# Performance work log

Hardware: AMD Instinct MI355X
Metric: run time of the kernel (lower is better)

## Reference

```python
"""Hybrid autoregressive decoder trunk, 2 layers, causal throughout.
Layer 0 (even): native sparse attention (compressed / selected / sliding-window branches, gated)
  in parallel with sliding-window GQA with per-head attention sinks; one combined input projection,
  head outputs concatenated into one output projection.
Layer 1 (odd): forgetting attention (FoX) in parallel with multi-head latent attention (MLA),
  same combined in/out projection scheme.
Every layer (macaron): x += 1/2 SwiGLU1(rms x); x += Mixer(rms x); x += 1/2 SwiGLU2(rms x).
Input x: (BATCH, SEQ, D_MODEL) float32. Output: (BATCH, SEQ, D_MODEL).
"""
import jax, jax.numpy as jnp
from jax import lax
import numpy as np

D_MODEL = 1024
BATCH = 2
SEQ = 8192
DEPTH = 2

HEAD_DIM = 64
BLOCK_Q = 128
ROPE_THETA = 10000.0
RMS_EPS = 1e-6
NEG_INF = -1e30
D_FF = 2816

NSA_HEADS = 8
NSA_KV_HEADS = 2
CMP_BLOCK = 32
CMP_STRIDE = 16
CMP_HIDDEN = 256
SLC_BLOCK = 64
N_SELECT = 16
NSA_WINDOW = 512
FORCE_SCORE = 1e9
SWA_HEADS = 8
SWA_KV_HEADS = 2
SWA_WINDOW = 128
FOX_HEADS = 8
MLA_HEADS = 8
MLA_Q_RANK = 256
MLA_KV_RANK = 128
MLA_NOPE_DIM = 64
MLA_ROPE_DIM = 32
MLA_V_DIM = 64

NSA_Q_COLS = NSA_HEADS * HEAD_DIM
NSA_KV_COLS = NSA_KV_HEADS * HEAD_DIM
NSA_GATE_COLS = 3 * NSA_HEADS
SWA_Q_COLS = SWA_HEADS * HEAD_DIM
SWA_KV_COLS = SWA_KV_HEADS * HEAD_DIM
EVEN_SPLITS = (NSA_Q_COLS,) + (NSA_KV_COLS,) * 6 + (NSA_GATE_COLS, SWA_Q_COLS, SWA_KV_COLS, SWA_KV_COLS)
EVEN_IN_COLS = sum(EVEN_SPLITS)
EVEN_OUT_COLS = NSA_Q_COLS + SWA_Q_COLS
FOX_COLS = FOX_HEADS * HEAD_DIM
ODD_SPLITS = (FOX_COLS, FOX_COLS, FOX_COLS, FOX_HEADS, MLA_Q_RANK, MLA_KV_RANK, MLA_ROPE_DIM)
ODD_IN_COLS = sum(ODD_SPLITS)
ODD_OUT_COLS = FOX_COLS + MLA_HEADS * MLA_V_DIM


def rms_norm(x, g):
    xf = x.astype(jnp.float32)
    y = xf * lax.rsqrt(jnp.mean(xf * xf, axis=-1, keepdims=True) + RMS_EPS)
    return (y * g.astype(jnp.float32)).astype(x.dtype)


def rope_tables(seq, dim):
    inv_freq = 1.0 / (ROPE_THETA ** (jnp.arange(0, dim, 2, dtype=jnp.float32) / dim))
    ang = jnp.arange(seq, dtype=jnp.float32)[:, None] * inv_freq[None, :]
    return jnp.cos(ang), jnp.sin(ang)


def apply_rope(t, cos, sin):
    half = t.shape[-1] // 2
    t1, t2 = t[..., :half], t[..., half:]
    c = cos.astype(t.dtype)
    s = sin.astype(t.dtype)
    return jnp.concatenate([t1 * c - t2 * s, t2 * c + t1 * s], axis=-1)


def rope_tail(t, cos, sin):
    return jnp.concatenate([t[..., :-MLA_ROPE_DIM], apply_rope(t[..., -MLA_ROPE_DIM:], cos, sin)], axis=-1)


def masked_softmax(logits, mask):
    logits = jnp.where(mask, logits, NEG_INF)
    m = jnp.max(logits, axis=-1, keepdims=True)
    e = jnp.where(mask, jnp.exp(logits - m), 0.0)
    return e / jnp.maximum(jnp.sum(e, axis=-1, keepdims=True), 1e-30)


def swiglu(h, w_gate, w_up, w_down):
    return (jax.nn.silu(h @ w_gate) * (h @ w_up)) @ w_down


def split_cols(t, sizes):
    return jnp.split(t, np.cumsum(sizes)[:-1].tolist(), axis=-1)


def to_heads(t, n):
    B, S, C = t.shape
    return t.reshape(B, S, n, C // n).transpose(0, 2, 1, 3)


def merge_heads(t):
    B, H, S, D = t.shape
    return t.transpose(0, 2, 1, 3).reshape(B, S, H * D)


def banded_attention(q, k, v, window, sinks=None):
    '''Causal sliding-window attention in banded query blocks.
    q: (B, Hk, G, S, D); k, v: (B, Hk, S, D). Key s is visible to query t iff t-window < s <= t.
    sinks: optional (Hk, G) per-head sink logits added to the softmax denominator.'''
    B, Hk, G, S, D = q.shape
    Q = BLOCK_Q
    nb = -(-window // Q)
    nq = S // Q
    pad = ((0, 0), (0, 0), (nb * Q, 0), (0, 0))
    kp = jnp.pad(k, pad).reshape(B, Hk, nq + nb, Q, D)
    vp = jnp.pad(v, pad).reshape(B, Hk, nq + nb, Q, v.shape[-1])
    kb = jnp.concatenate([kp[:, :, j:j + nq] for j in range(nb + 1)], axis=3)
    vb = jnp.concatenate([vp[:, :, j:j + nq] for j in range(nb + 1)], axis=3)
    qb = q.reshape(B, Hk, G, nq, Q, D)
    logits = jnp.einsum('bhgnqd,bhnkd->bhgnqk', qb, kb).astype(jnp.float32) * (D ** -0.5)
    blk = jnp.arange(nq)[:, None, None] * Q
    t = blk + jnp.arange(Q)[None, :, None]
    s = blk - nb * Q + jnp.arange((nb + 1) * Q)[None, None, :]
    mask = (s >= 0) & (s <= t) & (t - s < window)
    logits = jnp.where(mask, logits, NEG_INF)
    m = jnp.max(logits, axis=-1, keepdims=True)
    if sinks is not None:
        sk = sinks.astype(jnp.float32).reshape(1, Hk, G, 1, 1, 1)
        m = jnp.maximum(m, sk)
    e = jnp.where(mask, jnp.exp(logits - m), 0.0)
    denom = jnp.sum(e, axis=-1, keepdims=True)
    if sinks is not None:
        denom = denom + jnp.exp(sk - m)
    p = (e / denom).astype(v.dtype)
    o = jnp.einsum('bhgnqk,bhnkd->bhgnqd', p, vb)
    return o.reshape(B, Hk, G, S, v.shape[-1])


def compress_blocks(t, pos_emb, w1, w2):
    '''NSA compression: overlapping blocks of CMP_BLOCK tokens with stride CMP_STRIDE
    (CMP_BLOCK = 2 * CMP_STRIDE), intra-block position embedding, then a 2-layer MLP.
    t: (B, Hk, S, D) -> (B, Hk, S/CMP_STRIDE - 1, D).'''
    B, Hk, S, D = t.shape
    ch = t.reshape(B, Hk, S // CMP_STRIDE, CMP_STRIDE, D)
    blocks = jnp.concatenate([ch[:, :, :-1], ch[:, :, 1:]], axis=3) + pos_emb
    flat = blocks.reshape(B, Hk, blocks.shape[2], CMP_BLOCK * D)
    return jax.nn.silu(flat @ w1) @ w2


def nsa_compressed_selected(q_cmp, q_slc, k_cmp, v_cmp, k_slc, v_slc):
    '''Compressed-block branch and selected-block branch of NSA, swept over query blocks.
    q_cmp, q_slc: (B, Hk, G, S, D); k_cmp, v_cmp: (B, Hk, Nc, D); k_slc, v_slc: (B, Hk, S, D).
    Selection is shared by the G query heads of a KV group; the selected key blocks are gathered.'''
    B, Hk, G, S, D = q_cmp.shape
    Q = BLOCK_Q
    nq = S // Q
    nc = k_cmp.shape[2]
    ns = S // SLC_BLOCK
    n_sel = min(N_SELECT, ns)
    scale = D ** -0.5
    c_start = jnp.arange(nc)[:, None] * CMP_STRIDE
    s_start = jnp.arange(ns)[None, :] * SLC_BLOCK
    overlap = jnp.maximum(jnp.minimum(c_start + CMP_BLOCK, s_start + SLC_BLOCK) - jnp.maximum(c_start, s_start), 0).astype(jnp.float32)
    cmp_end = jnp.arange(nc) * CMP_STRIDE + CMP_BLOCK - 1
    k_blocks = k_slc.reshape(B, Hk, ns, SLC_BLOCK * D)
    v_blocks = v_slc.reshape(B, Hk, ns, SLC_BLOCK * D)
    b_idx = jnp.arange(B)[:, None, None]
    h_idx = jnp.arange(Hk)[None, :, None]
    blk_ids = jnp.arange(ns)
    n_keys = n_sel * SLC_BLOCK

    def one_block(args):
        n, qc, qs = args
        t = n * Q + jnp.arange(Q)
        lc = jnp.einsum('bhgqd,bhcd->bhgqc', qc, k_cmp).astype(jnp.float32) * scale
        pc = masked_softmax(lc, cmp_end[None, :] <= t[:, None])
        o_c = jnp.einsum('bhgqc,bhcd->bhgqd', pc.astype(v_cmp.dtype), v_cmp)
        imp = jnp.einsum('bhgqc,cs->bhqs', pc, overlap)
        cur = (t // SLC_BLOCK)[:, None]
        forced = (blk_ids == 0) | (blk_ids == cur) | (blk_ids == cur - 1)
        score = jnp.where(forced, FORCE_SCORE, jnp.where(blk_ids <= cur, imp, NEG_INF))
        _, idx = lax.top_k(score, n_sel)
        flat = idx.reshape(B, Hk, Q * n_sel)
        ks = k_blocks[b_idx, h_idx, flat].reshape(B, Hk, Q, n_keys, D)
        vs = v_blocks[b_idx, h_idx, flat].reshape(B, Hk, Q, n_keys, D)
        kpos = (idx[..., None] * SLC_BLOCK + jnp.arange(SLC_BLOCK)).reshape(B, Hk, Q, n_keys)
        ls = jnp.einsum('bhgqd,bhqkd->bhgqk', qs, ks).astype(jnp.float32) * scale
        ps = masked_softmax(ls, (kpos <= t[:, None])[:, :, None])
        o_s = jnp.einsum('bhgqk,bhqkd->bhgqd', ps.astype(vs.dtype), vs)
        return o_c, o_s

    def to_blocks(a):
        return jnp.moveaxis(a.reshape(B, Hk, G, nq, Q, D), 3, 0)

    def from_blocks(a):
        return jnp.moveaxis(a, 0, 3).reshape(B, Hk, G, S, D)

    o_c, o_s = lax.map(one_block, (jnp.arange(nq), to_blocks(q_cmp), to_blocks(q_slc)))
    return from_blocks(o_c), from_blocks(o_s)


def causal_block_attention(q, k, v, decay_cum=None):
    '''Dense causal softmax attention swept over 128-query blocks.
    q, k: (B, H, S, Dk); v: (B, H, S, Dv). decay_cum: optional (B, H, S) cumulative log forget
    gates; adds decay_cum[t] - decay_cum[s] to logit[t, s] (forgetting attention).'''
    B, H, S, Dk = q.shape
    Q = BLOCK_Q
    nq = S // Q
    scale = Dk ** -0.5
    key_pos = jnp.arange(S)
    qb = jnp.moveaxis(q.reshape(B, H, nq, Q, Dk), 2, 0)
    if decay_cum is None:
        xs = (jnp.arange(nq), qb)
    else:
        xs = (jnp.arange(nq), qb, jnp.moveaxis(decay_cum.reshape(B, H, nq, Q), 2, 0))

    def one_block(args):
        n, qi = args[0], args[1]
        t = n * Q + jnp.arange(Q)
        logits = jnp.einsum('bhqd,bhkd->bhqk', qi, k).astype(jnp.float32) * scale
        if decay_cum is not None:
            logits = logits + args[2][..., :, None] - decay_cum[:, :, None, :]
        p = masked_softmax(logits, key_pos[None, :] <= t[:, None])
        return jnp.einsum('bhqk,bhkd->bhqd', p.astype(v.dtype), v)

    o = lax.map(one_block, xs)
    return jnp.moveaxis(o, 0, 2).reshape(B, H, S, v.shape[-1])


def nsa_swa_mixer(h, w_in, nsa_gate_b, nsa_q_norm, nsa_kc_norm, nsa_ks_norm, nsa_kw_norm,
                  cmp_pos_k, cmp_pos_v, cmpk_w1, cmpk_w2, cmpv_w1, cmpv_w2,
                  swa_q_norm, swa_k_norm, swa_sinks, w_out):
    B, S, _ = h.shape
    (q_a, kc, vc, ks, vs, kw, vw, gate_logits, q_b, k_b, v_b) = split_cols(h @ w_in, EVEN_SPLITS)
    cos, sin = rope_tables(S, HEAD_DIM)
    ga = NSA_HEADS // NSA_KV_HEADS
    gb = SWA_HEADS // SWA_KV_HEADS
    qa = rms_norm(to_heads(q_a, NSA_HEADS), nsa_q_norm)
    qa_rot = apply_rope(qa, cos, sin)

    def grp(t):
        return t.reshape(B, NSA_KV_HEADS, ga, S, HEAD_DIM)

    k_cmp = rms_norm(compress_blocks(to_heads(kc, NSA_KV_HEADS), cmp_pos_k, cmpk_w1, cmpk_w2), nsa_kc_norm)
    v_cmp = compress_blocks(to_heads(vc, NSA_KV_HEADS), cmp_pos_v, cmpv_w1, cmpv_w2)
    k_slc = apply_rope(rms_norm(to_heads(ks, NSA_KV_HEADS), nsa_ks_norm), cos, sin)
    v_slc = to_heads(vs, NSA_KV_HEADS)
    k_win = apply_rope(rms_norm(to_heads(kw, NSA_KV_HEADS), nsa_kw_norm), cos, sin)
    v_win = to_heads(vw, NSA_KV_HEADS)
    o_cmp, o_slc = nsa_compressed_selected(grp(qa), grp(qa_rot), k_cmp, v_cmp, k_slc, v_slc)
    o_win = banded_attention(grp(qa_rot), k_win, v_win, NSA_WINDOW)
    gates = jax.nn.sigmoid(gate_logits + nsa_gate_b).reshape(B, S, NSA_HEADS, 3).transpose(0, 2, 1, 3)
    gates = gates.reshape(B, NSA_KV_HEADS, ga, S, 3)
    o_a = gates[..., 0:1] * o_cmp + gates[..., 1:2] * o_slc + gates[..., 2:3] * o_win
    o_a = o_a.reshape(B, NSA_HEADS, S, HEAD_DIM)
    qb = apply_rope(rms_norm(to_heads(q_b, SWA_HEADS), swa_q_norm), cos, sin)
    kb = apply_rope(rms_norm(to_heads(k_b, SWA_KV_HEADS), swa_k_norm), cos, sin)
    vb = to_heads(v_b, SWA_KV_HEADS)
    o_b = banded_attention(qb.reshape(B, SWA_KV_HEADS, gb, S, HEAD_DIM), kb, vb, SWA_WINDOW,
                           swa_sinks.reshape(SWA_KV_HEADS, gb))
    o_b = o_b.reshape(B, SWA_HEADS, S, HEAD_DIM)
    o = jnp.concatenate([merge_heads(o_a), merge_heads(o_b)], axis=-1)
    return o @ w_out


def fox_mla_mixer(h, w_in, fox_f_bias, fox_q_norm, fox_k_norm, mla_q_a_norm, mla_w_q_b,
                  mla_kv_a_norm, mla_w_kv_b, mla_q_norm, mla_k_norm, w_out):
    B, S, _ = h.shape
    q_c, k_c, v_c, f_c, c_q, c_kv, k_r = split_cols(h @ w_in, ODD_SPLITS)
    qf = rms_norm(to_heads(q_c, FOX_HEADS), fox_q_norm)
    kf = rms_norm(to_heads(k_c, FOX_HEADS), fox_k_norm)
    vf = to_heads(v_c, FOX_HEADS)
    log_f = jax.nn.log_sigmoid((f_c + fox_f_bias).astype(jnp.float32))
    decay_cum = jnp.cumsum(log_f, axis=1).transpose(0, 2, 1)
    o_fox = causal_block_attention(qf, kf, vf, decay_cum)
    qk_dim = MLA_NOPE_DIM + MLA_ROPE_DIM
    q = (rms_norm(c_q, mla_q_a_norm) @ mla_w_q_b).reshape(B, S, MLA_HEADS, qk_dim)
    kv = (rms_norm(c_kv, mla_kv_a_norm) @ mla_w_kv_b).reshape(B, S, MLA_HEADS, MLA_NOPE_DIM + MLA_V_DIM)
    k_nope, v_m = kv[..., :MLA_NOPE_DIM], kv[..., MLA_NOPE_DIM:]
    k_rope = jnp.broadcast_to(k_r[:, :, None, :], (B, S, MLA_HEADS, MLA_ROPE_DIM))
    k = jnp.concatenate([k_nope, k_rope], axis=-1)
    cos, sin = rope_tables(S, MLA_ROPE_DIM)
    q = rope_tail(rms_norm(q, mla_q_norm).transpose(0, 2, 1, 3), cos, sin)
    k = rope_tail(rms_norm(k, mla_k_norm).transpose(0, 2, 1, 3), cos, sin)
    o_mla = causal_block_attention(q, k, v_m.transpose(0, 2, 1, 3))
    o = jnp.concatenate([merge_heads(o_fox), merge_heads(o_mla)], axis=-1)
    return o @ w_out


def setup_inputs(seed: int = 0) -> dict:
    key = jax.random.key(seed)
    D, F, hd = D_MODEL, D_FF, HEAD_DIM

    def ffn(p):
        return [(p + 'norm', (D,), 'gain'), (p + 'w_gate', (D, F), 'w'),
                (p + 'w_up', (D, F), 'w'), (p + 'w_down', (F, D), 'w')]

    specs = [('x', (BATCH, SEQ, D), 'act')]
    specs += ffn('l0_ffn1_')
    specs += [('l0_mix_norm', (D,), 'gain'), ('l0_w_in', (D, EVEN_IN_COLS), 'w'),
              ('l0_nsa_gate_b', (NSA_GATE_COLS,), 'bias'),
              ('l0_nsa_q_norm', (hd,), 'gain'), ('l0_nsa_kc_norm', (hd,), 'gain'),
              ('l0_nsa_ks_norm', (hd,), 'gain'), ('l0_nsa_kw_norm', (hd,), 'gain'),
              ('l0_cmp_pos_k', (CMP_BLOCK, hd), 'bias'), ('l0_cmp_pos_v', (CMP_BLOCK, hd), 'bias'),
              ('l0_cmpk_w1', (CMP_BLOCK * hd, CMP_HIDDEN), 'w'), ('l0_cmpk_w2', (CMP_HIDDEN, hd), 'w'),
              ('l0_cmpv_w1', (CMP_BLOCK * hd, CMP_HIDDEN), 'w'), ('l0_cmpv_w2', (CMP_HIDDEN, hd), 'w'),
              ('l0_swa_q_norm', (hd,), 'gain'), ('l0_swa_k_norm', (hd,), 'gain'),
              ('l0_swa_sinks', (SWA_HEADS,), 'sink'), ('l0_w_out', (EVEN_OUT_COLS, D), 'w')]
    specs += ffn('l0_ffn2_')
    specs += ffn('l1_ffn1_')
    specs += [('l1_mix_norm', (D,), 'gain'), ('l1_w_in', (D, ODD_IN_COLS), 'w'),
              ('l1_fox_f_bias', (FOX_HEADS,), 'forget'),
              ('l1_fox_q_norm', (hd,), 'gain'), ('l1_fox_k_norm', (hd,), 'gain'),
              ('l1_mla_q_a_norm', (MLA_Q_RANK,), 'gain'),
              ('l1_mla_w_q_b', (MLA_Q_RANK, MLA_HEADS * (MLA_NOPE_DIM + MLA_ROPE_DIM)), 'w'),
              ('l1_mla_kv_a_norm', (MLA_KV_RANK,), 'gain'),
              ('l1_mla_w_kv_b', (MLA_KV_RANK, MLA_HEADS * (MLA_NOPE_DIM + MLA_V_DIM)), 'w'),
              ('l1_mla_q_norm', (MLA_NOPE_DIM + MLA_ROPE_DIM,), 'gain'),
              ('l1_mla_k_norm', (MLA_NOPE_DIM + MLA_ROPE_DIM,), 'gain'),
              ('l1_w_out', (ODD_OUT_COLS, D), 'w')]
    specs += ffn('l1_ffn2_')
    keys = jax.random.split(key, len(specs))
    out = {}
    for k, (name, shape, kind) in zip(keys, specs):
        if kind == 'act':
            val = jax.random.normal(k, shape, jnp.float32)
        elif kind == 'w':
            val = jax.random.normal(k, shape, jnp.float32) * (shape[0] ** -0.5)
        elif kind == 'gain':
            val = 1.0 + 0.02 * jax.random.normal(k, shape, jnp.float32)
        elif kind == 'bias':
            val = 0.02 * jax.random.normal(k, shape, jnp.float32)
        elif kind == 'sink':
            val = 0.5 * jax.random.normal(k, shape, jnp.float32)
        else:
            val = jax.random.uniform(k, shape, jnp.float32, minval=1.0, maxval=4.0)
        out[name] = val
    return out


def reference(x,
              l0_ffn1_norm, l0_ffn1_w_gate, l0_ffn1_w_up, l0_ffn1_w_down,
              l0_mix_norm, l0_w_in, l0_nsa_gate_b,
              l0_nsa_q_norm, l0_nsa_kc_norm, l0_nsa_ks_norm, l0_nsa_kw_norm,
              l0_cmp_pos_k, l0_cmp_pos_v, l0_cmpk_w1, l0_cmpk_w2, l0_cmpv_w1, l0_cmpv_w2,
              l0_swa_q_norm, l0_swa_k_norm, l0_swa_sinks, l0_w_out,
              l0_ffn2_norm, l0_ffn2_w_gate, l0_ffn2_w_up, l0_ffn2_w_down,
              l1_ffn1_norm, l1_ffn1_w_gate, l1_ffn1_w_up, l1_ffn1_w_down,
              l1_mix_norm, l1_w_in, l1_fox_f_bias, l1_fox_q_norm, l1_fox_k_norm,
              l1_mla_q_a_norm, l1_mla_w_q_b, l1_mla_kv_a_norm, l1_mla_w_kv_b,
              l1_mla_q_norm, l1_mla_k_norm, l1_w_out,
              l1_ffn2_norm, l1_ffn2_w_gate, l1_ffn2_w_up, l1_ffn2_w_down):
    ffn1 = [(l0_ffn1_norm, l0_ffn1_w_gate, l0_ffn1_w_up, l0_ffn1_w_down),
            (l1_ffn1_norm, l1_ffn1_w_gate, l1_ffn1_w_up, l1_ffn1_w_down)]
    ffn2 = [(l0_ffn2_norm, l0_ffn2_w_gate, l0_ffn2_w_up, l0_ffn2_w_down),
            (l1_ffn2_norm, l1_ffn2_w_gate, l1_ffn2_w_up, l1_ffn2_w_down)]
    mix_norms = [l0_mix_norm, l1_mix_norm]
    mix_params = [
        (l0_w_in, l0_nsa_gate_b, l0_nsa_q_norm, l0_nsa_kc_norm, l0_nsa_ks_norm, l0_nsa_kw_norm,
         l0_cmp_pos_k, l0_cmp_pos_v, l0_cmpk_w1, l0_cmpk_w2, l0_cmpv_w1, l0_cmpv_w2,
         l0_swa_q_norm, l0_swa_k_norm, l0_swa_sinks, l0_w_out),
        (l1_w_in, l1_fox_f_bias, l1_fox_q_norm, l1_fox_k_norm, l1_mla_q_a_norm, l1_mla_w_q_b,
         l1_mla_kv_a_norm, l1_mla_w_kv_b, l1_mla_q_norm, l1_mla_k_norm, l1_w_out)]
    mix_fns = (nsa_swa_mixer, fox_mla_mixer)
    for l in range(DEPTH):
        n1, g1, u1, d1 = ffn1[l]
        x = x + 0.5 * swiglu(rms_norm(x, n1), g1, u1, d1)
        x = x + mix_fns[l % 2](rms_norm(x, mix_norms[l]), *mix_params[l])
        n2, g2, u2, d2 = ffn2[l]
        x = x + 0.5 * swiglu(rms_norm(x, n2), g2, u2, d2)
    return x
```

## Files before the change

### kernel.hip

```cpp
#include <hip/hip_runtime.h>
#include <hip/hip_cooperative_groups.h>
#include <cstdio>
#include <cstdint>
namespace cg = cooperative_groups;

#define GAS __attribute__((address_space(1)))
#define LAS __attribute__((address_space(3)))
typedef unsigned short bf16;
typedef unsigned v4u __attribute__((ext_vector_type(4)));
typedef unsigned v2u __attribute__((ext_vector_type(2)));
typedef float f32x4 __attribute__((ext_vector_type(4)));
typedef float f32x2 __attribute__((ext_vector_type(2)));
typedef short bf16x8 __attribute__((ext_vector_type(8)));
typedef __bf16 bf16x2_t __attribute__((ext_vector_type(2)));

constexpr int NTOK = 16384, SEQ = 8192, DM = 1024, FF = 2816;
constexpr float EPS = 1e-6f;
constexpr float LOG2E = 1.4426950408889634f;
constexpr float C2_64 = 0.125f * LOG2E;
constexpr float C2_96 = 0.10206207261596575f * LOG2E;
constexpr int NWAVES = 8;

constexpr size_t MiB = 1u << 20, KiB = 1u << 10;
constexpr size_t OFF_CTL = 0, CTL_BYTES = 64 * KiB;
constexpr size_t OFF_SSQ = 1 * MiB;
constexpr size_t OFF_ROPE64C = 2 * MiB, OFF_ROPE64S = 3 * MiB;
constexpr size_t OFF_ROPE32C = 4 * MiB, OFF_ROPE32S = 4 * MiB + 512 * KiB;
constexpr size_t OFF_GATES = 5 * MiB;
constexpr size_t OFF_CBIAS = 6 * MiB + 512 * KiB;
constexpr size_t OFF_SSQCQ = 7 * MiB, OFF_SSQCKV = 7 * MiB + 256 * KiB;
constexpr size_t OFF_SSQKR = 6 * MiB + 768 * KiB;
constexpr size_t OFF_DC2 = 7 * MiB + 512 * KiB;
constexpr size_t OFF_FRAW = 8 * MiB;
constexpr size_t OFF_KR = 8 * MiB + 512 * KiB;
constexpr size_t OFF_WG = 9 * MiB + 512 * KiB;
constexpr size_t OFF_W2K = OFF_WG + 64 * KiB, OFF_W2V = OFF_W2K + 32 * KiB;
constexpr size_t OFF_KCMP = 10 * MiB, OFF_VCMP = 10 * MiB + 256 * KiB;
constexpr size_t OFF_HID = 11 * MiB;
constexpr size_t OFF_WGU = 13 * MiB;
constexpr size_t OFF_WD = 57 * MiB;
constexpr size_t SZ_WGU = 11 * MiB, SZ_WD = 5 * MiB + 512 * KiB;
constexpr size_t OFF_WIN0 = 79 * MiB, OFF_WIN1 = 83 * MiB, OFF_WOUT0 = 87 * MiB, OFF_WOUT1 = 89 * MiB;
constexpr size_t OFF_WQB = 91 * MiB, OFF_WKVB = 91 * MiB + 512 * KiB;
constexpr size_t OFF_W1K = 92 * MiB, OFF_W1V = 93 * MiB;
constexpr size_t OFF_XBA = 94 * MiB, OFF_ACTA = 126 * MiB;
constexpr size_t OFF_XBB = 126 * MiB, OFF_ACTB = 158 * MiB;
constexpr size_t OFF_QO = 126 * MiB;
constexpr size_t OFF_QC = 158 * MiB;
constexpr size_t OFF_OACC = 208 * MiB;
constexpr size_t OFF_KV8 = 174 * MiB;
constexpr size_t SZ_KV = 4 * MiB;
constexpr size_t OFF_QF = 126 * MiB;
constexpr size_t OFF_KF = 146 * MiB;
constexpr size_t OFF_VF = 166 * MiB;
constexpr size_t OFF_QM = 182 * MiB;
constexpr size_t OFF_VM = 206 * MiB;
constexpr size_t OFF_KM = 222 * MiB;
constexpr size_t OFF_CQ = 13 * MiB;
constexpr size_t OFF_CKV = 24 * MiB;
constexpr size_t OFF_O1 = 13 * MiB;
constexpr size_t OFF_QAUG = 246 * MiB;
constexpr size_t WS_END = 256 * MiB;

__device__ __forceinline__ unsigned f2bf(float f) { unsigned u = __builtin_bit_cast(unsigned, f); return (u + 0x7fffu + ((u >> 16) & 1u)) >> 16; }
__device__ __forceinline__ unsigned pk2(float lo, float hi) { f32x2 v = {lo, hi}; bf16x2_t b = __builtin_convertvector(v, bf16x2_t); return __builtin_bit_cast(unsigned, b); }
__device__ __forceinline__ float bflo(unsigned w) { return __builtin_bit_cast(float, w << 16); }
__device__ __forceinline__ float bfhi(unsigned w) { return __builtin_bit_cast(float, w & 0xffff0000u); }
__device__ __forceinline__ float bf2f(bf16 h) { return __builtin_bit_cast(float, (unsigned)h << 16); }
__device__ __forceinline__ float ex2(float x) { return __builtin_amdgcn_exp2f(x); }
__device__ __forceinline__ float rsq(float x) { return __builtin_amdgcn_rsqf(x); }
#define LDS_WAIT() asm volatile("s_waitcnt lgkmcnt(0)" ::: "memory")
#define VM_WAIT() asm volatile("s_waitcnt vmcnt(0)" ::: "memory")

template <int DQK> __device__ __forceinline__ size_t ktile_off(int t, int c) { return (size_t)(t >> 6) * (64 * DQK) + c * 512 + (t & 63) * 8; }
__device__ __forceinline__ size_t vtile_off(int t, int d) { return (size_t)(t >> 6) * 4096 + (d >> 5) * 2048 + (t & 63) * 32 + (d & 31); }
namespace pg8 {
constexpr int BM = 256, BK = 64, HALF = 128, HTB = HALF * BK * 2, STAGE_BYTES = 8 * HTB, NXCD = 8, WGM = 8;
__device__ __forceinline__ int lds_byte(int r, int c) { const int st = (r >> 4) * 2 + (c >> 5), rr = r & 15, cc = c & 31, ob = rr * 64 + cc * 2; return st * 1024 + (ob ^ (((ob >> 9) & 1) << 5)); }
__device__ __forceinline__ void stage_rc(int b, int& R, int& C) { const int st = b / 1024, sb = b % 1024, swz = sb ^ (((sb >> 9) & 1) << 5); R = (st >> 1) * 16 + swz / 64; C = (st & 1) * 32 + (swz % 64) / 2; }
__device__ __forceinline__ int perm32(int rho) { const int n = rho >> 4, i = rho & 15; return 8 * (i >> 2) + 4 * n + (i & 3); }
struct Unit { int pm, pn; };
struct StaticOrder {
    int nM, nN, nwg, G, c;
    __device__ __forceinline__ void init(int M, int N, int G_, int c_) { nM = M / BM; nN = N / BM; nwg = nM * nN; G = G_; c = c_; }
    __device__ __forceinline__ bool next(int i, Unit& u) const {
        const int L = i * G + c; if (L >= nwg) return false;
        int wgid = L; { const int q = nwg / NXCD, r = nwg % NXCD, xcd = wgid % NXCD, off = wgid / NXCD; wgid = (xcd < r ? xcd * (q + 1) : r * (q + 1) + (xcd - r) * q) + off; }
        const int nig = WGM * nN, gid = wgid / nig, fm = gid * WGM, gsz = (nM - fm) < WGM ? (nM - fm) : WGM;
        u.pm = fm + ((wgid % nig) % gsz); u.pn = (wgid % nig) / gsz; return true;
    }
};
}

typedef const float* fptr_t;
typedef LAS fptr_t* InTab;
enum { EPI_GATEUP = 0, EPI_RESID = 1, EPI_L0IN = 2, EPI_L1IN = 3, EPI_QB = 4, EPI_KVB = 5, EPI_CMP1 = 6 };
struct GemmDesc {
    const bf16* A; const bf16* Bt; int M, N, K, lda;
    int ep;
    float* out;
    InTab in;
    unsigned char* ws;
};

__device__ __forceinline__ float row_rstd16(const GAS float* ssq, int r, float inv_n) {
    const f32x4 a = *(const GAS f32x4*)(ssq + (size_t)r * 4);
    return rsq(((a[0] + a[1]) + (a[2] + a[3])) * inv_n + EPS);
}
__device__ __forceinline__ float row_rstd4(const GAS float* ssq, int r, float inv_n) {
    const f32x4 a = *(const GAS f32x4*)(ssq + (size_t)r * 4);
    return rsq(((a[0] + a[1]) + (a[2] + a[3])) * inv_n + EPS);
}
__device__ __forceinline__ float silu_f(float g) { return g * __builtin_amdgcn_rcpf(1.0f + ex2(-g * LOG2E)); }
__device__ __forceinline__ v4u pack8(const f32x4 a, const f32x4 b) { v4u w; w.x = pk2(a[0], a[1]); w.y = pk2(a[2], a[3]); w.z = pk2(b[0], b[1]); w.w = pk2(b[2], b[3]); return w; }

__device__ __forceinline__ void head_norm_rope(f32x4 (&v)[2][2], f32x4 (&w)[2][2], int mode, const GAS float* gain, const GAS float* cosT, const GAS float* sinT, int t, int fq) {
    if (mode == 0) return;
    float ss = 0.f;
#pragma unroll
    for (int bj = 0; bj < 2; ++bj)
#pragma unroll
        for (int n = 0; n < 2; ++n) ss += (v[bj][n][0] * v[bj][n][0] + v[bj][n][1] * v[bj][n][1]) + (v[bj][n][2] * v[bj][n][2] + v[bj][n][3] * v[bj][n][3]);
    ss += __shfl_xor(ss, 16); ss += __shfl_xor(ss, 32);
    const float r = rsq(ss * (1.0f / 64.0f) + EPS);
#pragma unroll
    for (int bj = 0; bj < 2; ++bj)
#pragma unroll
        for (int n = 0; n < 2; ++n) { const f32x4 g = *(const GAS f32x4*)(gain + 32 * bj + 8 * fq + 4 * n); v[bj][n] = v[bj][n] * r * g; }
    if (mode == 2) {
#pragma unroll
        for (int n = 0; n < 2; ++n) {
            const f32x4 c = *(const GAS f32x4*)(cosT + (size_t)t * 32 + 8 * fq + 4 * n), s = *(const GAS f32x4*)(sinT + (size_t)t * 32 + 8 * fq + 4 * n);
            w[0][n] = v[0][n] * c - v[1][n] * s; w[1][n] = v[1][n] * c + v[0][n] * s;
        }
    }
}

template <int EPI> __device__ __forceinline__ void gemm_epilogue(const GemmDesc& g_, const f32x4 (&acc)[2][2][4][2], const pg8::Unit& u, int wr, int wc, int fr, int fq) {
    asm volatile("" : "+v"(fr), "+v"(fq));
    GemmDesc g = g_;
    { unsigned long long w_ = (unsigned long long)g.ws; asm volatile("" : "+s"(w_)); g.ws = (unsigned char*)w_; }
    { unsigned t_ = (unsigned)(uintptr_t)g.in; asm volatile("" : "+s"(t_)); g.in = (InTab)(uintptr_t)t_; }
    const int rbase = u.pm * 256 + wr * 64 + fr;
    if constexpr (EPI == EPI_GATEUP) {
        const int col0 = u.pn * 128 + wc * 32 + 8 * fq;
#pragma unroll
        for (int ai = 0; ai < 2; ++ai)
#pragma unroll
            for (int m = 0; m < 4; ++m) {
                const int r = rbase + ai * 128 + m * 16; const float rs = row_rstd16((const GAS float*)(g.ws + OFF_SSQ), r, 1.0f / 1024.0f);
                const float k1 = -rs * LOG2E, rs2 = rs * rs;
                f32x4 a[2];
#pragma unroll
                for (int n = 0; n < 2; ++n) { const f32x4 ga = acc[ai][0][m][n], ua = acc[ai][1][m][n]; const f32x4 x = ga * k1, gu = ga * ua;
                    const f32x4 rc = {__builtin_amdgcn_rcpf(1.0f + ex2(x[0])), __builtin_amdgcn_rcpf(1.0f + ex2(x[1])), __builtin_amdgcn_rcpf(1.0f + ex2(x[2])), __builtin_amdgcn_rcpf(1.0f + ex2(x[3]))};
                    a[n] = gu * (rc * rs2); }
                *(GAS v4u*)((GAS bf16*)(g.ws + ((g.ep & 1) ? OFF_ACTB : OFF_ACTA)) + (size_t)r * FF + col0) = pack8(a[0], a[1]);
            }
    } else if constexpr (EPI == EPI_RESID) {
        const GAS float* xin32 = (const GAS float*)g.in[0]; GAS float* xout = (GAS float*)g.out;
        const GAS bf16* xsrc = (const GAS bf16*)(g.ws + ((g.ep & 16) ? OFF_XBB : OFF_XBA)); GAS bf16* xb = (GAS bf16*)(g.ws + ((g.ep & 2) ? OFF_XBB : OFF_XBA)); GAS float* ssq_out = (GAS float*)(g.ws + OFF_SSQ);
        const float alpha = (g.ep & 4) ? 1.0f : 0.5f; const bool first = (g.ep & 1) != 0, last = (g.ep & 32) != 0;
        LAS float* red = (LAS float*)((LAS unsigned char*)g.in - 1024 + 2048);
#pragma unroll
        for (int ai = 0; ai < 2; ++ai)
#pragma unroll
            for (int m = 0; m < 4; ++m) {
                const int r = rbase + ai * 128 + m * 16; float ss = 0.f;
#pragma unroll
                for (int bj = 0; bj < 2; ++bj)
#pragma unroll
                    for (int n = 0; n < 2; ++n) {
                        const size_t off = (size_t)r * DM + u.pn * 256 + bj * 128 + wc * 32 + n * 16 + 4 * fq;
                        f32x4 xo;
                        if (first) xo = *(const GAS f32x4*)(xin32 + off);
                        else { const v2u w = *(const GAS v2u*)(xsrc + off); xo = (f32x4){bflo(w.x), bfhi(w.x), bflo(w.y), bfhi(w.y)}; }
                        const f32x4 xn = xo + acc[ai][bj][m][n] * alpha;
                        if (last) *(GAS f32x4*)(xout + off) = xn;
                        else { v2u w; w.x = pk2(xn[0], xn[1]); w.y = pk2(xn[2], xn[3]); *(GAS v2u*)(xb + off) = w;
                            const f32x4 xq = {bflo(w.x), bfhi(w.x), bflo(w.y), bfhi(w.y)};
                            ss += (xq[0] * xq[0] + xq[1] * xq[1]) + (xq[2] * xq[2] + xq[3] * xq[3]); }
                    }
                ss += __shfl_xor(ss, 16); ss += __shfl_xor(ss, 32);
                if (!last && fq == 0) red[(wr * 128 + ai * 64 + m * 16 + fr) * 4 + wc] = ss;
            }
        if (!last) {
            asm volatile("s_waitcnt lgkmcnt(0)\n\ts_barrier" ::: "memory");
            const int tid_ = wr * 256 + wc * 64 + (fq * 16 + fr);
            if (tid_ < 256) { const int rr = tid_; const int wr2 = rr >> 7, rem = rr & 127, ai2 = rem >> 6, m2 = (rem >> 4) & 3, fr2 = rem & 15;
                const f32x4 p = *(const LAS f32x4*)(red + rr * 4);
                ssq_out[(size_t)(u.pm * 256 + wr2 * 64 + ai2 * 128 + m2 * 16 + fr2) * 4 + u.pn] = (p[0] + p[1]) + (p[2] + p[3]); }
            asm volatile("s_waitcnt lgkmcnt(0)\n\ts_barrier" ::: "memory");
        }
    } else if constexpr (EPI == EPI_L0IN) {
        const int pn = u.pn, hh = wc; int mode; const GAS float* gain = nullptr; GAS bf16* dst; GAS bf16* dst2 = nullptr; int tokmajor, pitch, colofs, isv_ = 0; float sc = 1.f;
        GAS unsigned char* ws = (GAS unsigned char*)g.ws;
        if (pn < 2) { mode = 2; gain = (const GAS float*)g.in[8]; dst = (GAS bf16*)(ws + OFF_QO); dst2 = (GAS bf16*)(ws + OFF_QC); tokmajor = 1; pitch = 1024; colofs = (pn * 4 + hh) * 64; sc = C2_64; }
        else if (pn < 4) { mode = 2; gain = (const GAS float*)g.in[18]; dst = (GAS bf16*)(ws + OFF_QO); tokmajor = 1; pitch = 1024; colofs = 512 + ((pn - 2) * 4 + hh) * 64; sc = C2_64; }
        else { const int isv = hh >> 1, hk = hh & 1; const int tens = (pn - 4) * 2 + isv; isv_ = isv;
            dst = (GAS bf16*)(ws + OFF_KV8 + (size_t)tens * SZ_KV) + (size_t)hk * SEQ * 64; tokmajor = 0; pitch = 64; colofs = 0;
            if (isv || pn == 4) mode = 0; else { mode = 2; gain = (const GAS float*)((pn == 5) ? g.in[10] : (pn == 6) ? g.in[11] : g.in[19]); } }
        const GAS float* cosT = (const GAS float*)(ws + OFF_ROPE64C); const GAS float* sinT = (const GAS float*)(ws + OFF_ROPE64S);
#pragma unroll
        for (int ai = 0; ai < 2; ++ai)
#pragma unroll
            for (int m = 0; m < 4; ++m) {
                const int r = rbase + ai * 128 + m * 16; const float rs = row_rstd16((const GAS float*)(g.ws + OFF_SSQ), r, 1.0f / 1024.0f);
                const int t = r & (SEQ - 1), b = r >> 13;
                f32x4 v[2][2], w[2][2];
#pragma unroll
                for (int bj = 0; bj < 2; ++bj)
#pragma unroll
                    for (int n = 0; n < 2; ++n) v[bj][n] = acc[ai][bj][m][n] * rs;
                head_norm_rope(v, w, mode, gain, cosT, sinT, t, fq);
                GAS bf16 *plo, *phi;
                if (tokmajor) { plo = dst + (size_t)r * pitch + colofs + 8 * fq; phi = plo + 32; }
                else if (pn == 4) { plo = dst + ((size_t)b * 2 * SEQ + t) * 64 + 8 * fq; phi = plo + 32; }
                else if (isv_) { GAS bf16* sl = dst + (size_t)b * 2 * SEQ * 64; plo = sl + vtile_off(t, 8 * fq); phi = sl + vtile_off(t, 32 + 8 * fq); }
                else { GAS bf16* sl = dst + (size_t)b * 2 * SEQ * 64; plo = sl + ktile_off<64>(t, fq); phi = sl + ktile_off<64>(t, 4 + fq); }
                if (mode == 2) {
                    *(GAS v4u*)(plo) = pack8(w[0][0] * sc, w[0][1] * sc); *(GAS v4u*)(phi) = pack8(w[1][0] * sc, w[1][1] * sc);
                    if (dst2) { GAS bf16* rp2 = dst2 + (size_t)r * 512 + colofs; *(GAS v4u*)(rp2 + 8 * fq) = pack8(v[0][0] * sc, v[0][1] * sc); *(GAS v4u*)(rp2 + 32 + 8 * fq) = pack8(v[1][0] * sc, v[1][1] * sc); }
                } else {
                    *(GAS v4u*)(plo) = pack8(v[0][0], v[0][1]); *(GAS v4u*)(phi) = pack8(v[1][0], v[1][1]);
                }
            }
    } else if constexpr (EPI == EPI_L1IN) {
        const int pn = u.pn; GAS unsigned char* ws = (GAS unsigned char*)g.ws;
        if (pn < 6) {
            const int hh = wc, h = (pn & 1) * 4 + hh; const int which = pn >> 1;
            const GAS float* gain = (const GAS float*)(which == 0 ? g.in[33] : g.in[34]); const int mode = which == 2 ? 0 : 1; const float sc = which == 0 ? C2_64 : 1.f;
#pragma unroll
            for (int ai = 0; ai < 2; ++ai)
#pragma unroll
                for (int m = 0; m < 4; ++m) {
                    const int r = rbase + ai * 128 + m * 16; const float rs = row_rstd16((const GAS float*)(g.ws + OFF_SSQ), r, 1.0f / 1024.0f);
                    const int t = r & (SEQ - 1), b = r >> 13;
                    f32x4 v[2][2], w[2][2];
#pragma unroll
                    for (int bj = 0; bj < 2; ++bj)
#pragma unroll
                        for (int n = 0; n < 2; ++n) v[bj][n] = acc[ai][bj][m][n] * rs;
                    head_norm_rope(v, w, mode, gain, nullptr, nullptr, t, fq);
                    GAS bf16 *plo, *phi;
                    if (which == 0) { plo = (GAS bf16*)(ws + OFF_QF) + ((size_t)r * 8 + h) * 80 + 8 * fq; phi = plo + 32; }
                    else if (which == 1) { GAS bf16* sl = (GAS bf16*)(ws + OFF_KF) + ((size_t)b * 8 + h) * SEQ * 80; plo = sl + ktile_off<80>(t, fq); phi = sl + ktile_off<80>(t, 4 + fq); }
                    else { GAS bf16* sl = (GAS bf16*)(ws + OFF_VF) + ((size_t)b * 8 + h) * SEQ * 64; plo = sl + vtile_off(t, 8 * fq); phi = sl + vtile_off(t, 32 + 8 * fq); }
                    *(GAS v4u*)(plo) = pack8(v[0][0] * sc, v[0][1] * sc); *(GAS v4u*)(phi) = pack8(v[1][0] * sc, v[1][1] * sc);
                }
        } else {
#pragma unroll
            for (int ai = 0; ai < 2; ++ai)
#pragma unroll
                for (int m = 0; m < 4; ++m) {
                    const int r = rbase + ai * 128 + m * 16; const float rs = row_rstd16((const GAS float*)(g.ws + OFF_SSQ), r, 1.0f / 1024.0f);
                    f32x4 v[2][2];
#pragma unroll
                    for (int bj = 0; bj < 2; ++bj)
#pragma unroll
                        for (int n = 0; n < 2; ++n) v[bj][n] = acc[ai][bj][m][n] * rs;
                    float s0 = 0.f, s1 = 0.f;
#pragma unroll
                    for (int n = 0; n < 2; ++n) { s0 += (v[0][n][0] * v[0][n][0] + v[0][n][1] * v[0][n][1]) + (v[0][n][2] * v[0][n][2] + v[0][n][3] * v[0][n][3]);
                                                  s1 += (v[1][n][0] * v[1][n][0] + v[1][n][1] * v[1][n][1]) + (v[1][n][2] * v[1][n][2] + v[1][n][3] * v[1][n][3]); }
                    if (pn == 6) {
                        GAS bf16* rowp = (GAS bf16*)(ws + OFF_CQ) + (size_t)r * 256 + wc * 32 + 8 * fq;
                        *(GAS v4u*)(rowp) = pack8(v[0][0], v[0][1]); *(GAS v4u*)(rowp + 128) = pack8(v[1][0], v[1][1]);
                        float ss = s0 + s1; ss += __shfl_xor(ss, 16); ss += __shfl_xor(ss, 32);
                        if (fq == 0) ((GAS float*)(ws + OFF_SSQCQ))[(size_t)r * 4 + wc] = ss;
                    } else {
                        GAS bf16* rowp = (GAS bf16*)(ws + OFF_CKV) + (size_t)r * 128 + wc * 32 + 8 * fq;
                        *(GAS v4u*)(rowp) = pack8(v[0][0], v[0][1]);
                        float ss = s0; ss += __shfl_xor(ss, 16); ss += __shfl_xor(ss, 32);
                        if (fq == 0) ((GAS float*)(ws + OFF_SSQCKV))[(size_t)r * 4 + wc] = ss;
                        if (wc == 0) { *(GAS v4u*)((GAS bf16*)(ws + OFF_KR) + (size_t)r * 32 + 8 * fq) = pack8(v[1][0], v[1][1]);
                            float sr = s1; sr += __shfl_xor(sr, 16); sr += __shfl_xor(sr, 32); if (fq == 0) ((GAS float*)(ws + OFF_SSQKR))[r] = sr; }
                        if (wc == 1 && fq == 0) { GAS float* fp = (GAS float*)(ws + OFF_FRAW) + (size_t)(r >> 13) * 8 * SEQ + (r & (SEQ - 1));
#pragma unroll
                            for (int hh2 = 0; hh2 < 4; ++hh2) { fp[(size_t)hh2 * SEQ] = v[1][0][hh2]; fp[(size_t)(4 + hh2) * SEQ] = v[1][1][hh2]; } }
                    }
                }
        }
    } else if constexpr (EPI == EPI_QB) {
        GAS unsigned char* ws = (GAS unsigned char*)g.ws;
#pragma unroll
        for (int ai = 0; ai < 2; ++ai)
#pragma unroll
            for (int m = 0; m < 4; ++m) {
                const int r = rbase + ai * 128 + m * 16; const float rs = row_rstd4((const GAS float*)(ws + OFF_SSQCQ), r, 1.0f / 256.0f);
                GAS bf16* rowp = (GAS bf16*)(ws + OFF_QM) + (size_t)r * 768 + u.pn * 256 + wc * 32 + 8 * fq;
                *(GAS v4u*)(rowp) = pack8(acc[ai][0][m][0] * rs, acc[ai][0][m][1] * rs); *(GAS v4u*)(rowp + 128) = pack8(acc[ai][1][m][0] * rs, acc[ai][1][m][1] * rs);
            }
    } else if constexpr (EPI == EPI_KVB) {
        GAS unsigned char* ws = (GAS unsigned char*)g.ws; const int h = u.pn * 2 + (wc & 1); const bool isv = wc >= 2;
        const GAS float* gk = (const GAS float*)g.in[40]; const GAS float* c32 = (const GAS float*)(ws + OFF_ROPE32C); const GAS float* s32 = (const GAS float*)(ws + OFF_ROPE32S);
#pragma unroll
        for (int ai = 0; ai < 2; ++ai)
#pragma unroll
            for (int m = 0; m < 4; ++m) {
                const int r = rbase + ai * 128 + m * 16; const float rs = row_rstd4((const GAS float*)(ws + OFF_SSQCKV), r, 1.0f / 128.0f);
                const int t = r & (SEQ - 1), b = r >> 13;
                f32x4 v[2][2];
#pragma unroll
                for (int bj = 0; bj < 2; ++bj)
#pragma unroll
                    for (int n = 0; n < 2; ++n) v[bj][n] = acc[ai][bj][m][n] * rs;
                if (isv) {
                    GAS bf16* sl = (GAS bf16*)(ws + OFF_VM) + ((size_t)b * 8 + h) * SEQ * 64;
                    *(GAS v4u*)(sl + vtile_off(t, 8 * fq)) = pack8(v[0][0], v[0][1]); *(GAS v4u*)(sl + vtile_off(t, 32 + 8 * fq)) = pack8(v[1][0], v[1][1]);
                } else {
                    float ss = 0.f;
#pragma unroll
                    for (int bj = 0; bj < 2; ++bj)
#pragma unroll
                        for (int n = 0; n < 2; ++n) ss += (v[bj][n][0] * v[bj][n][0] + v[bj][n][1] * v[bj][n][1]) + (v[bj][n][2] * v[bj][n][2] + v[bj][n][3] * v[bj][n][3]);
                    ss += __shfl_xor(ss, 16); ss += __shfl_xor(ss, 32);
                    const float rn = rsq((ss + ((const GAS float*)(ws + OFF_SSQKR))[r]) * (1.0f / 96.0f) + EPS);
                    GAS bf16* sl = (GAS bf16*)(ws + OFF_KM) + ((size_t)b * 8 + h) * SEQ * 96;
#pragma unroll
                    for (int bj = 0; bj < 2; ++bj) { const f32x4 g0 = *(const GAS f32x4*)(gk + 32 * bj + 8 * fq), g1 = *(const GAS f32x4*)(gk + 32 * bj + 8 * fq + 4);
                        *(GAS v4u*)(sl + ktile_off<96>(t, 4 * bj + fq)) = pack8(v[bj][0] * rn * g0, v[bj][1] * rn * g1); }
                    if (fq < 2) {
                        const GAS bf16* kr = (const GAS bf16*)(ws + OFF_KR) + (size_t)r * 32; const v4u wa = *(const GAS v4u*)(kr + 8 * fq), wb = *(const GAS v4u*)(kr + 16 + 8 * fq);
                        const f32x4 a0 = {bflo(wa.x), bfhi(wa.x), bflo(wa.y), bfhi(wa.y)}, a1 = {bflo(wa.z), bfhi(wa.z), bflo(wa.w), bfhi(wa.w)};
                        const f32x4 b0 = {bflo(wb.x), bfhi(wb.x), bflo(wb.y), bfhi(wb.y)}, b1 = {bflo(wb.z), bfhi(wb.z), bflo(wb.w), bfhi(wb.w)};
                        const f32x4 ga0 = *(const GAS f32x4*)(gk + 64 + 8 * fq), ga1 = *(const GAS f32x4*)(gk + 68 + 8 * fq), gb0 = *(const GAS f32x4*)(gk + 80 + 8 * fq), gb1 = *(const GAS f32x4*)(gk + 84 + 8 * fq);
                        const f32x4 c0 = *(const GAS f32x4*)(c32 + (size_t)t * 16 + 8 * fq), c1 = *(const GAS f32x4*)(c32 + (size_t)t * 16 + 8 * fq + 4), s0 = *(const GAS f32x4*)(s32 + (size_t)t * 16 + 8 * fq), s1 = *(const GAS f32x4*)(s32 + (size_t)t * 16 + 8 * fq + 4);
                        const f32x4 xa0 = a0 * rn * ga0, xa1 = a1 * rn * ga1, xb0 = b0 * rn * gb0, xb1 = b1 * rn * gb1;
                        *(GAS v4u*)(sl + ktile_off<96>(t, 8 + fq)) = pack8(xa0 * c0 - xb0 * s0, xa1 * c1 - xb1 * s1);
                        *(GAS v4u*)(sl + ktile_off<96>(t, 10 + fq)) = pack8(xb0 * c0 + xa0 * s0, xb1 * c1 + xa1 * s1);
                    }
                }
            }
    } else {
        const GAS float* bias = (const GAS float*)(g.ws + OFF_CBIAS) + g.ep * 256; GAS bf16* o0 = (GAS bf16*)(g.ws + OFF_HID) + (size_t)g.ep * 2048 * 256;
#pragma unroll
        for (int bj = 0; bj < 2; ++bj) {
            const int col0 = bj * 128 + wc * 32 + 8 * fq; const f32x4 b0 = *(const GAS f32x4*)(bias + col0), b1 = *(const GAS f32x4*)(bias + col0 + 4);
#pragma unroll
            for (int ai = 0; ai < 2; ++ai)
#pragma unroll
                for (int m = 0; m < 4; ++m) {
                    const int r = rbase + ai * 128 + m * 16; const f32x4 x0 = acc[ai][bj][m][0] + b0, x1 = acc[ai][bj][m][1] + b1;
                    const f32x4 y0 = {silu_f(x0[0]), silu_f(x0[1]), silu_f(x0[2]), silu_f(x0[3])}, y1 = {silu_f(x1[0]), silu_f(x1[1]), silu_f(x1[2]), silu_f(x1[3])};
                    *(GAS v4u*)(o0 + (size_t)r * 256 + col0) = pack8(y0, y1);
                }
        }
    }
}

template <int EPI> __device__ __forceinline__ void gemm_phase(LAS unsigned char* lds, const GemmDesc& g, int G, int cblk) {
    constexpr bool PERM = (EPI != EPI_RESID);
    using namespace pg8;
    int tid = threadIdx.x; asm volatile("" : "+v"(tid));
    const int wid = __builtin_amdgcn_readfirstlane(tid >> 6), lane = tid & 63, wr = wid >> 2, wc = wid & 3, fr = lane & 15, fq = lane >> 4;
    const int K = g.K, nt = K / BK, lda = g.lda;
    StaticOrder S; S.init(g.M, g.N, G, cblk);
    unsigned voffA[2], voffB[2];
#pragma unroll
    for (int i = 0; i < 2; ++i) { int R, C; stage_rc(tid * 16 + i * 8192, R, C); const int Rb = PERM ? ((R & ~31) + perm32(R & 31)) : R;
        voffA[i] = (unsigned)(R * lda + C) * 2u; voffB[i] = (unsigned)(Rb * K + C) * 2u; }
    const size_t kstep = (size_t)(BK * 2);
    const size_t hstepA = (size_t)HALF * lda * 2, hstepB = (size_t)HALF * K * 2;
    const size_t tstepA = 2 * hstepA, tstepB = 2 * hstepB;
    const unsigned ldsw = (unsigned)wid * 1024u;
    const int aoff = lds_byte(wr * 64 + fr, fq * 8), boff = lds_byte(wc * 32 + fr, fq * 8);
#define PG8_SA(b, h) (((b) * 2 + (h)) * HTB)
#define PG8_SB(b, h) ((4 + (b) * 2 + (h)) * HTB)
#define PG8_STAGE(bufoff, gbase, voff) do { _Pragma("unroll") for (int _i = 0; _i < 2; ++_i) \
        __builtin_amdgcn_global_load_lds((const unsigned*)((const char*)(gbase) + (voff)[_i]), (LAS unsigned*)(lds + (bufoff) + ldsw + _i * 8192), 16, 0, 0); } while (0)
#define PG8_LDA(dst, b, h) do { _Pragma("unroll") for (int m = 0; m < 4; ++m) _Pragma("unroll") for (int k = 0; k < 2; ++k) dst[m][k] = *(const LAS bf16x8*)(lds + PG8_SA(b, h) + aoff + m * 2048 + k * 1024); } while (0)
#define PG8_LDB(dst, b, h) do { _Pragma("unroll") for (int n = 0; n < 2; ++n) _Pragma("unroll") for (int k = 0; k < 2; ++k) dst[n][k] = *(const LAS bf16x8*)(lds + PG8_SB(b, h) + boff + n * 2048 + k * 1024); } while (0)
#define PG8_MMA(ai, bj, At, Bt) do { __builtin_amdgcn_s_setprio(1); _Pragma("unroll") for (int m = 0; m < 4; ++m) _Pragma("unroll") for (int n = 0; n < 2; ++n) _Pragma("unroll") for (int k = 0; k < 2; ++k) \
        acc[ai][bj][m][n] = __builtin_amdgcn_mfma_f32_16x16x32_bf16(Bt[n][k], At[m][k], acc[ai][bj][m][n], 0, 0, 0); __builtin_amdgcn_s_setprio(0); } while (0)
#define PG8_WAIT_V(n) asm volatile("s_waitcnt vmcnt(" #n ")" ::: "memory")
#define PG8_WAIT_L(n) asm volatile("s_waitcnt lgkmcnt(" #n ")" ::: "memory")
#define PG8_BAR __builtin_amdgcn_s_barrier()
#define PG8_SCHED __builtin_amdgcn_sched_barrier(0)
    Unit cur, nxt; int ui = 0;
    if (!S.next(0, cur)) return;
    f32x4 acc[2][2][4][2];
#pragma unroll
    for (int a = 0; a < 2; ++a)
#pragma unroll
        for (int b = 0; b < 2; ++b)
#pragma unroll
            for (int m = 0; m < 4; ++m)
#pragma unroll
                for (int n = 0; n < 2; ++n) acc[a][b][m][n] = (f32x4){0.f, 0.f, 0.f, 0.f};
    bf16x8 At[4][2], B0[2][2], B1[2][2];
    const char* cA = (const char*)g.A + (size_t)cur.pm * tstepA; const char* cB = (const char*)g.Bt + (size_t)cur.pn * tstepB;
    PG8_STAGE(PG8_SB(0, 0), cB, voffB); PG8_STAGE(PG8_SB(0, 1), cB + hstepB, voffB); PG8_STAGE(PG8_SA(0, 0), cA, voffA); PG8_STAGE(PG8_SA(0, 1), cA + hstepA, voffA);
    if (wr == 1) PG8_BAR;
    PG8_WAIT_V(2); PG8_BAR;
    PG8_STAGE(PG8_SB(1, 0), cB + kstep, voffB); PG8_STAGE(PG8_SA(1, 0), cA + kstep, voffA); PG8_STAGE(PG8_SB(1, 1), cB + hstepB + kstep, voffB);
    PG8_WAIT_V(6); PG8_BAR;
    for (;;) {
        const bool has_next = S.next(ui + 1, nxt);
        const char* nA = has_next ? (const char*)g.A + (size_t)nxt.pm * tstepA : cA; const char* nB = has_next ? (const char*)g.Bt + (size_t)nxt.pn * tstepB : cB;
        for (int t = 0; t < nt; t += 2) {
            const bool last = (t == nt - 2);
            const char* a1 = cA + (size_t)(t + 1) * kstep;
            const char* a2 = last ? nA : cA + (size_t)(t + 2) * kstep; const char* b2 = last ? nB : cB + (size_t)(t + 2) * kstep;
            const char* a3 = a2 + kstep; const char* b3 = b2 + kstep;
            PG8_LDB(B0, 0, 0); PG8_LDB(B1, 0, 1); PG8_SCHED; PG8_LDA(At, 0, 0); PG8_STAGE(PG8_SA(1, 1), a1 + hstepA, voffA);
            PG8_WAIT_V(8); PG8_WAIT_L(0); PG8_BAR; PG8_MMA(0, 0, At, B0); PG8_MMA(0, 1, At, B1); PG8_BAR; PG8_SCHED;
            PG8_LDA(At, 0, 1); PG8_STAGE(PG8_SB(0, 0), b2, voffB); PG8_STAGE(PG8_SB(0, 1), b2 + hstepB, voffB); PG8_STAGE(PG8_SA(0, 0), a2, voffA);
            PG8_WAIT_V(8); PG8_WAIT_L(0); PG8_BAR; PG8_MMA(1, 0, At, B0); PG8_MMA(1, 1, At, B1); PG8_BAR; PG8_SCHED;
            PG8_LDB(B0, 1, 0); PG8_LDB(B1, 1, 1); PG8_SCHED; PG8_LDA(At, 1, 0); PG8_STAGE(PG8_SA(0, 1), a2 + hstepA, voffA);
            PG8_WAIT_V(8); PG8_WAIT_L(0); PG8_BAR; PG8_MMA(0, 0, At, B0); PG8_MMA(0, 1, At, B1); PG8_BAR; PG8_SCHED;
            PG8_LDA(At, 1, 1); PG8_STAGE(PG8_SB(1, 0), b3, voffB); PG8_STAGE(PG8_SB(1, 1), b3 + hstepB, voffB); PG8_STAGE(PG8_SA(1, 0), a3, voffA);
            PG8_WAIT_V(8); PG8_WAIT_L(0); PG8_BAR; PG8_MMA(1, 0, At, B0); PG8_MMA(1, 1, At, B1); PG8_BAR; PG8_SCHED;
        }
        if (wr == 0) PG8_BAR;
        gemm_epilogue<EPI>(g, acc, cur, wr, wc, fr, fq);
        if (!has_next) break;
#pragma unroll
        for (int a = 0; a < 2; ++a)
#pragma unroll
            for (int b = 0; b < 2; ++b)
#pragma unroll
                for (int m = 0; m < 4; ++m)
#pragma unroll
                    for (int n = 0; n < 2; ++n) acc[a][b][m][n] = (f32x4){0.f, 0.f, 0.f, 0.f};
        cur = nxt; cA = nA; cB = nB; ++ui;
        if (wr == 1) PG8_BAR;
    }
    PG8_WAIT_V(0);
    PG8_BAR;
#undef PG8_SA
#undef PG8_SB
#undef PG8_STAGE
#undef PG8_LDA
#undef PG8_LDB
#undef PG8_MMA
#undef PG8_WAIT_V
#undef PG8_WAIT_L
#undef PG8_BAR
#undef PG8_SCHED
}

#define XB_TMO      128
#define XB_XCNT(j)  (256  + 64 * (j))
#define XB_XSUB(j)  (1280 + 64 * (j))
#define XB_XGEN(j)  (2304 + 64 * (j))
#define XB_TOP      3328
#define XB_TOPGEN   3392
#define XCD_BAR_WORDS 3456
#define XB_SPIN_CAP (1u << 23)
__device__ __forceinline__ unsigned xb_ld(unsigned* p)              { return __hip_atomic_load(p, __ATOMIC_RELAXED, __HIP_MEMORY_SCOPE_AGENT); }
__device__ __forceinline__ unsigned xb_add(unsigned* p, unsigned v) { return __hip_atomic_fetch_add(p, v, __ATOMIC_RELAXED, __HIP_MEMORY_SCOPE_AGENT); }
__device__ __forceinline__ unsigned xb_xcc_id() { return (unsigned)__builtin_amdgcn_s_getreg((3 << 11) | 20) & 0xFu; }
#define XB_SPIN(cond, bar) do { unsigned _sp = 0; while (cond) { __builtin_amdgcn_s_sleep(1); \
    if ((++_sp & 255u) == 0u) { if (xb_ld(&(bar)[XB_TMO])) break; if (_sp > XB_SPIN_CAP) { atomicAdd(&(bar)[XB_TMO], 1u); break; } } } } while (0)
struct XcdBarrier { unsigned* bar; unsigned x; volatile LAS unsigned* st; };
__device__ __forceinline__ XcdBarrier xcd_barrier_post(unsigned* bar, volatile LAS unsigned* st) {
    XcdBarrier b; b.bar = bar; b.x = xb_xcc_id(); b.st = st;
    if (threadIdx.x == 0) st[2] = xb_add(&bar[XB_XCNT(b.x)], 1u);
    return b;
}
__device__ __forceinline__ void xcd_barrier_complete(unsigned* bar, unsigned x, unsigned& nloc, unsigned& nx) {
    const unsigned G = gridDim.x * gridDim.y * gridDim.z;
    unsigned sum, cnt, mine, sp = 0u;
    for (;;) {
        sum = 0u; cnt = 0u; mine = 0u;
#pragma unroll
        for (unsigned j = 0; j < 16; ++j) { const unsigned c = xb_ld(&bar[XB_XCNT(j)]); sum += c; cnt += (c > 0u) ? 1u : 0u; mine = (j == x) ? c : mine; }
        if (sum == G) break;
        __builtin_amdgcn_s_sleep(1);
        if ((++sp & 255u) == 0u) { if (xb_ld(&bar[XB_TMO])) break; if (sp > XB_SPIN_CAP) { atomicAdd(&bar[XB_TMO], 1u); break; } }
    }
    nloc = mine > 0u ? mine : 1u; nx = cnt > 0u ? cnt : 1u;
}
__device__ __forceinline__ void xcd_barrier(const XcdBarrier& b, bool global = true) {
    asm volatile("s_waitcnt vmcnt(0)" ::: "memory");
    __syncthreads();
    if (threadIdx.x == 0) {
        unsigned* bar = b.bar;
        __builtin_amdgcn_s_waitcnt(0);
        unsigned nloc = b.st[0], nx = b.st[1];
        if (nloc == 0u) { xcd_barrier_complete(bar, b.x, nloc, nx); b.st[0] = nloc; b.st[1] = nx; }
        const unsigned old = xb_add(&bar[XB_XSUB(b.x)], 1u);
        const unsigned gen = old / nloc;
        if (!global) {
            if (old + 1u == (gen + 1u) * nloc) xb_add(&bar[XB_XGEN(b.x)], 1u);
            else XB_SPIN(xb_ld(&bar[XB_XGEN(b.x)]) == gen, bar);
            __builtin_amdgcn_fence(__ATOMIC_ACQUIRE, "agent");
            asm volatile("s_waitcnt vmcnt(0)" ::: "memory");
        } else if (old + 1u == (gen + 1u) * nloc) {
            __builtin_amdgcn_fence(__ATOMIC_RELEASE, "agent");
            asm volatile("s_waitcnt vmcnt(0)" ::: "memory");
            const unsigned og = xb_add(&bar[XB_TOP], 1u);
            const unsigned tg = og / nx;
            if (og + 1u == (tg + 1u) * nx) xb_add(&bar[XB_TOPGEN], 1u);
            else XB_SPIN(xb_ld(&bar[XB_TOPGEN]) == tg, bar);
            __builtin_amdgcn_fence(__ATOMIC_ACQUIRE, "agent");
            xb_add(&bar[XB_XGEN(b.x)], 1u);
            asm volatile("s_waitcnt vmcnt(0)" ::: "memory");
        } else {
            XB_SPIN(xb_ld(&bar[XB_XGEN(b.x)]) == gen, bar);
            __builtin_amdgcn_fence(__ATOMIC_ACQUIRE, "agent");
            asm volatile("s_waitcnt vmcnt(0)" ::: "memory");
        }
    }
    __syncthreads();
}

struct Frame {
    LAS unsigned char* lds; int tid, lane, wave, vcu, G;
    InTab in; float* out; unsigned char* ws;
};

__device__ __forceinline__ float wave_sum(float v) {
#pragma unroll
    for (int o = 1; o < 64; o <<= 1) v += __shfl_xor(v, o);
    return v;
}

enum { MAP_IDENT = 0, MAP_L0IN = 1, MAP_L1IN = 2, MAP_GATE0 = 3, MAP_GU = 4, MAP_KVB = 5 };
__device__ __forceinline__ int map_src(int kind, int n, int nsrc) {
    if (kind == MAP_IDENT) return n < nsrc ? n : -1;
    if (kind == MAP_GATE0) return n < 24 ? 1280 + n : -1;
    if (kind == MAP_GU) { const int tile = n >> 8, w = n & 127; return tile * 128 + w; }
    const int pn = n >> 8, slot = n & 255;
    const int hh = (slot >> 5) & 3, d = 32 * (slot >> 7) + (slot & 31), L = pn * 256 + hh * 64 + d;
    if (kind == MAP_KVB) return (2 * pn + (hh & 1)) * 128 + (hh >> 1) * 64 + d;
    if (kind == MAP_L0IN) {
        if (L < 512) return L;
        if (L < 1024) return 1304 + (L - 512);
        if (L < 1792) return 512 + (L - 1024);
        return 1816 + (L - 1792);
    }
    if (pn < 6) return L;
    if (pn == 6) return 1544 + slot;
    if (slot < 128) return 1800 + slot;
    if (slot < 160) return 1928 + (slot - 128);
    if (slot < 168) return 1536 + (slot - 160);
    return -1;
}
struct WDesc { const float* src; const float* src2; int K, nsrc, ndst; bf16* dst; const float* gain; int kind; };
__device__ __forceinline__ void conv_load(const WDesc& w, int item, int lane, f32x4 (&v)[8], float (&g)[8]) {
    const int nblk = w.ndst / 32, kb = item / nblk, nb = item % nblk, k0 = 64 * kb, n0 = 32 * nb;
    const int nq = 4 * (lane & 7), kr = lane >> 3; const int sc = map_src(w.kind, n0 + nq, w.nsrc);
    const float* src = (w.kind == MAP_GU && (n0 & 128)) ? w.src2 : w.src;
#pragma unroll
    for (int i = 0; i < 8; ++i) { const int kk = 8 * i + kr; v[i] = (f32x4){0.f, 0.f, 0.f, 0.f}; if (sc >= 0) v[i] = *(const f32x4*)(src + (size_t)(k0 + kk) * w.nsrc + sc); }
#pragma unroll
    for (int i = 0; i < 8; ++i) { g[i] = 1.f; if (w.gain) g[i] = w.gain[k0 + 8 * i + kr]; }
}
__device__ __forceinline__ void conv_finish(const WDesc& w, LAS float* scr, int item, int lane, const f32x4 (&v)[8], const float (&g)[8]) {
    const int nblk = w.ndst / 32, kb = item / nblk, nb = item % nblk, k0 = 64 * kb, n0 = 32 * nb;
    const int nq = 4 * (lane & 7), kr = lane >> 3;
#pragma unroll
    for (int i = 0; i < 8; ++i) { const int kk = 8 * i + kr; const float gsc = g[i];
        LAS float* d = scr + kk * 33 + nq; d[0] = v[i][0] * gsc; d[1] = v[i][1] * gsc; d[2] = v[i][2] * gsc; d[3] = v[i][3] * gsc; }
    LDS_WAIT(); asm volatile("" ::: "memory");
    const int c = lane & 7;
#pragma unroll
    for (int j = 0; j < 4; ++j) { const int nn = (lane >> 3) + 8 * j; const LAS float* s = scr + (8 * c) * 33 + nn;
        v4u o; o.x = pk2(s[0 * 33], s[1 * 33]); o.y = pk2(s[2 * 33], s[3 * 33]); o.z = pk2(s[4 * 33], s[5 * 33]); o.w = pk2(s[6 * 33], s[7 * 33]);
        *(v4u*)(w.dst + (size_t)(n0 + nn) * w.K + k0 + 8 * c) = o; }
    LDS_WAIT(); asm volatile("" ::: "memory");
}
constexpr int NMAT = 19;
__device__ __forceinline__ WDesc get_wdesc(const Frame& F, int id) {
    WDesc w; w.src2 = nullptr; w.gain = nullptr; w.kind = MAP_IDENT;
    InTab in = F.in; unsigned char* ws = F.ws;
    if (id < 4) { const int nb = id == 0 ? 1 : id == 1 ? 22 : id == 2 ? 26 : 42;
        w.src = in[nb + 1]; w.src2 = in[nb + 2]; w.gain = in[nb]; w.K = 1024; w.nsrc = FF; w.ndst = 2 * FF; w.dst = (bf16*)(ws + OFF_WGU + id * SZ_WGU); w.kind = MAP_GU; }
    else if (id < 8) { const int f = id - 4; const int nb = f == 0 ? 1 : f == 1 ? 22 : f == 2 ? 26 : 42;
        w.src = in[nb + 3]; w.K = FF; w.nsrc = 1024; w.ndst = 1024; w.dst = (bf16*)(ws + OFF_WD + f * SZ_WD); }
    else if (id == 8) { w.src = in[6]; w.gain = in[5]; w.K = 1024; w.nsrc = 2072; w.ndst = 2048; w.dst = (bf16*)(ws + OFF_WIN0); w.kind = MAP_L0IN; }
    else if (id == 9) { w.src = in[6]; w.gain = in[5]; w.K = 1024; w.nsrc = 2072; w.ndst = 32; w.dst = (bf16*)(ws + OFF_WG); w.kind = MAP_GATE0; }
    else if (id == 10) { w.src = in[21]; w.K = 1024; w.nsrc = 1024; w.ndst = 1024; w.dst = (bf16*)(ws + OFF_WOUT0); }
    else if (id == 11) { w.src = in[31]; w.gain = in[30]; w.K = 1024; w.nsrc = 1960; w.ndst = 2048; w.dst = (bf16*)(ws + OFF_WIN1); w.kind = MAP_L1IN; }
    else if (id == 12) { w.src = in[41]; w.K = 1024; w.nsrc = 1024; w.ndst = 1024; w.dst = (bf16*)(ws + OFF_WOUT1); }
    else if (id == 13) { w.src = in[36]; w.gain = in[35]; w.K = 256; w.nsrc = 768; w.ndst = 768; w.dst = (bf16*)(ws + OFF_WQB); }
    else if (id == 14) { w.src = in[38]; w.gain = in[37]; w.K = 128; w.nsrc = 1024; w.ndst = 1024; w.dst = (bf16*)(ws + OFF_WKVB); w.kind = MAP_KVB; }
    else if (id == 15) { w.src = in[14]; w.K = 2048; w.nsrc = 256; w.ndst = 256; w.dst = (bf16*)(ws + OFF_W1K); }
    else if (id == 16) { w.src = in[16]; w.K = 2048; w.nsrc = 256; w.ndst = 256; w.dst = (bf16*)(ws + OFF_W1V); }
    else if (id == 17) { w.src = in[15]; w.K = 256; w.nsrc = 64; w.ndst = 64; w.dst = (bf16*)(ws + OFF_W2K); }
    else { w.src = in[17]; w.K = 256; w.nsrc = 64; w.ndst = 64; w.dst = (bf16*)(ws + OFF_W2V); }
    return w;
}
__device__ __forceinline__ void convert_mats(Frame& F, unsigned mask, int gw, int NGW) {
    LAS float* scr = (LAS float*)(F.lds + F.wave * 16384);
    int base = 0;
    for (int id = 0; id < NMAT; ++id) {
        if (!((mask >> id) & 1u)) continue;
        const WDesc w = get_wdesc(F, id); const int nit = (w.K / 64) * (w.ndst / 32);
        int first = (gw - base) % NGW; if (first < 0) first += NGW;
        if (first < nit) { f32x4 va[8], vb[8]; float ga[8], gb[8]; conv_load(w, first, F.lane, va, ga);
            for (int it = first; it < nit; it += 2 * NGW) {
                if (it + NGW < nit) conv_load(w, it + NGW, F.lane, vb, gb);
                conv_finish(w, scr, it, F.lane, va, ga);
                if (it + NGW < nit) { if (it + 2 * NGW < nit) conv_load(w, it + 2 * NGW, F.lane, va, ga); conv_finish(w, scr, it + NGW, F.lane, vb, gb); }
            } }
        base = (base + nit) % NGW;
    }
}
constexpr unsigned MATS_P0 = (1u << 0) | (1u << 4) | (1u << 8);
constexpr unsigned MATS_P1 = (1u << 9) | (1u << 10) | (1u << 15) | (1u << 16) | (1u << 17) | (1u << 18);
constexpr unsigned MATS_P4 = (1u << 1) | (1u << 5) | (1u << 2) | (1u << 3) | (1u << 6) | (1u << 7) | (1u << 11) | (1u << 12) | (1u << 13) | (1u << 14);
constexpr unsigned MATS_P7 = 0u;
static_assert((MATS_P0 | MATS_P1 | MATS_P4 | MATS_P7) == (1u << NMAT) - 1u && (MATS_P0 & MATS_P1) == 0 && ((MATS_P0 | MATS_P1) & MATS_P4) == 0 && ((MATS_P0 | MATS_P1 | MATS_P4) & MATS_P7) == 0, "every matrix converted exactly once");
__device__ __forceinline__ void p0_prologue(Frame& F) {
    const int gw = F.vcu * NWAVES + F.wave, NGW = F.G * NWAVES;
    convert_mats(F, MATS_P0, gw, NGW);
    { const float* x = F.in[0]; bf16* xb = (bf16*)(F.ws + OFF_XBA); float* ssq = (float*)(F.ws + OFF_SSQ);
      for (int m0 = gw; m0 < NTOK; m0 += 8 * NGW) {
        f32x4 v[8][4];
#pragma unroll
        for (int q = 0; q < 8; ++q) { const int m = m0 + q * NGW; if (m < NTOK) { const f32x4* xr = (const f32x4*)(x + (size_t)m * DM) + F.lane;
#pragma unroll
            for (int j = 0; j < 4; ++j) v[q][j] = xr[64 * j]; } }
#pragma unroll
        for (int q = 0; q < 8; ++q) { const int m = m0 + q * NGW; if (m < NTOK) { float s = 0.f; v2u* o8 = (v2u*)(xb + (size_t)m * DM) + F.lane;
#pragma unroll
            for (int j = 0; j < 4; ++j) { const f32x4 t = v[q][j]; s += (t[0] * t[0] + t[1] * t[1]) + (t[2] * t[2] + t[3] * t[3]); v2u w; w.x = pk2(t[0], t[1]); w.y = pk2(t[2], t[3]); o8[64 * j] = w; }
            s = wave_sum(s);
            if (F.lane < 4) ssq[(size_t)m * 4 + F.lane] = F.lane == 0 ? s : 0.f; } }
      } }
    { float* c64 = (float*)(F.ws + OFF_ROPE64C); float* s64 = (float*)(F.ws + OFF_ROPE64S); float* c32 = (float*)(F.ws + OFF_ROPE32C); float* s32 = (float*)(F.ws + OFF_ROPE32S);
      const int gt = F.vcu * 512 + F.tid, NT = F.G * 512;
      for (int e = gt; e < SEQ * 32; e += NT) { const int t = e >> 5, i = e & 31; const float inv = 1.0f / powf(10000.0f, (float)(2 * i) / 64.0f); const float ang = (float)t * inv; c64[e] = cosf(ang); s64[e] = sinf(ang); }
      for (int e = gt; e < SEQ * 16; e += NT) { const int t = e >> 4, i = e & 15; const float inv = 1.0f / powf(10000.0f, (float)(2 * i) / 32.0f); const float ang = (float)t * inv; c32[e] = cosf(ang); s32[e] = sinf(ang); } }
    if (F.vcu < 256) {
        __syncthreads();
        const int oi = 2 * F.vcu + (F.tid >> 8), kv = oi >> 8, n = oi & 255, kc = F.tid & 255; const float* pos = F.in[kv ? 13 : 12]; const float* w1 = F.in[kv ? 16 : 14];
        float s = 0.f;
#pragma unroll
        for (int k = 0; k < 8; ++k) s += pos[kc * 8 + k] * w1[(size_t)(kc * 8 + k) * 256 + n];
        s = wave_sum(s);
        LAS float* red = (LAS float*)(F.lds);
        if (F.lane == 0) red[F.wave] = s;
        __syncthreads();
        if (F.tid < 2) ((float*)(F.ws + OFF_CBIAS))[2 * F.vcu + F.tid] = (red[4 * F.tid] + red[4 * F.tid + 1]) + (red[4 * F.tid + 2] + red[4 * F.tid + 3]);
        __syncthreads();
    }
}

__device__ __forceinline__ void gates_phase(Frame& F, int gw, int NGW) {
    const int lane = F.lane, fr = lane & 15, fq = lane >> 4;
    const bf16* xb = (const bf16*)(F.ws + OFF_XBA); const bf16* wg = (const bf16*)(F.ws + OFF_WG); const GAS float* ssq = (const GAS float*)(F.ws + OFF_SSQ);
    float* gates = (float*)(F.ws + OFF_GATES); const float* gb = F.in[7];
    for (int task = gw; task < NTOK / 16; task += NGW) {
        const int r0 = task * 16; f32x4 acc0 = {0.f, 0.f, 0.f, 0.f}, acc1 = {0.f, 0.f, 0.f, 0.f};
        const bf16* ap = xb + (size_t)(r0 + fr) * DM + 8 * fq; const bf16* bp0 = wg + (size_t)fr * DM + 8 * fq; const bf16* bp1 = wg + (size_t)(16 + fr) * DM + 8 * fq;
#pragma unroll 8
        for (int k = 0; k < DM; k += 32) {
            const bf16x8 a = *(const bf16x8*)(ap + k), b0 = *(const bf16x8*)(bp0 + k), b1 = *(const bf16x8*)(bp1 + k);
            acc0 = __builtin_amdgcn_mfma_f32_16x16x32_bf16(a, b0, acc0, 0, 0, 0); acc1 = __builtin_amdgcn_mfma_f32_16x16x32_bf16(a, b1, acc1, 0, 0, 0);
        }
#pragma unroll
        for (int j = 0; j < 4; ++j) { const int r = r0 + 4 * fq + j; const float rs = row_rstd16(ssq, r, 1.0f / 1024.0f);
            { const float z = acc0[j] * rs + gb[fr]; gates[(size_t)r * 24 + fr] = __builtin_amdgcn_rcpf(1.0f + ex2(-z * LOG2E)); }
            if (fr < 8) { const float z = acc1[j] * rs + gb[16 + fr]; gates[(size_t)r * 24 + 16 + fr] = __builtin_amdgcn_rcpf(1.0f + ex2(-z * LOG2E)); } }
    }
}
__device__ __forceinline__ void cmp2_tile(Frame& F, int kv, int pm) {
    const int lane = F.lane, fr = lane & 15, fq = lane >> 4;
    const bf16* hid = (const bf16*)(F.ws + OFF_HID) + (size_t)kv * 2048 * 256; const bf16* w2 = (const bf16*)(F.ws + (kv ? OFF_W2V : OFF_W2K));
    bf16* out = (bf16*)(F.ws + (kv ? OFF_VCMP : OFF_KCMP)); const float* gain = F.in[9];
    for (int rt = F.wave; rt < 16; rt += NWAVES) {
        const int r0 = pm * 256 + rt * 16; f32x4 acc[4];
#pragma unroll
        for (int c = 0; c < 4; ++c) acc[c] = (f32x4){0.f, 0.f, 0.f, 0.f};
        const bf16* ap = hid + (size_t)(r0 + fr) * 256 + 8 * fq;
#pragma unroll
        for (int k = 0; k < 256; k += 32) { const bf16x8 a = *(const bf16x8*)(ap + k);
#pragma unroll
            for (int c = 0; c < 4; ++c) { const bf16x8 b = *(const bf16x8*)(w2 + (size_t)(c * 16 + fr) * 256 + 8 * fq + k); acc[c] = __builtin_amdgcn_mfma_f32_16x16x32_bf16(a, b, acc[c], 0, 0, 0); } }
#pragma unroll
        for (int j = 0; j < 4; ++j) {
            float v[4];
#pragma unroll
            for (int c = 0; c < 4; ++c) v[c] = acc[c][j];
            if (kv == 0) { float ss = (v[0] * v[0] + v[1] * v[1]) + (v[2] * v[2] + v[3] * v[3]);
                ss += __shfl_xor(ss, 1); ss += __shfl_xor(ss, 2); ss += __shfl_xor(ss, 4); ss += __shfl_xor(ss, 8);
                const float r = rsq(ss * (1.0f / 64.0f) + EPS);
#pragma unroll
                for (int c = 0; c < 4; ++c) v[c] = v[c] * r * gain[c * 16 + fr]; }
#pragma unroll
            for (int c = 0; c < 4; ++c) { const int rr = r0 + 4 * fq + j, slab = rr >> 9, i = rr & 511, d = c * 16 + fr;
                out[(size_t)slab * 512 * 64 + (kv ? vtile_off(i, d) : ktile_off<64>(i, d >> 3) + (d & 7))] = (bf16)f2bf(v[c]); }
        }
    }
}

__device__ __forceinline__ void fox_scan(Frame& F, int bh) {
    const int b = bh >> 3, h = bh & 7; const float* fraw = (const float*)(F.ws + OFF_FRAW); const float fb = F.in[32][h];
    LAS float* red = (LAS float*)(F.lds);
    float v[16]; float run = 0.f; const int t0 = F.tid * 16;
#pragma unroll
    for (int i = 0; i < 16; ++i) { const float x = fraw[(size_t)bh * SEQ + t0 + i] + fb; const float ls2 = fminf(x, 0.f) * LOG2E - __builtin_amdgcn_logf(1.0f + ex2(-fabsf(x) * LOG2E)); run += ls2; v[i] = run; }
    float inc = run;
#pragma unroll
    for (int off = 1; off < 64; off <<= 1) { const float y = __shfl_up(inc, off); if (F.lane >= off) inc += y; }
    __syncthreads();
    if (F.lane == 63) red[F.wave] = inc;
    __syncthreads();
    float wbase = 0.f;
    for (int w = 0; w < F.wave; ++w) wbase += red[w];
    const float excl = wbase + inc - run;
    float* dc = (float*)(F.ws + OFF_DC2) + (size_t)bh * SEQ;
    bf16* QF = (bf16*)(F.ws + OFF_QF); bf16* KF = (bf16*)(F.ws + OFF_KF);
#pragma unroll
    for (int i = 0; i < 16; ++i) { const float val = excl + v[i]; const int t = t0 + i; dc[t] = val;
        const unsigned h1 = f2bf(val); const float r1 = val - bf2f((bf16)h1); const unsigned h2 = f2bf(r1); const float r2 = r1 - bf2f((bf16)h2); const unsigned h3 = f2bf(r2);
        const unsigned one = 0x3F80u;
        v4u qa; qa.x = one | (one << 16); qa.y = one | (h1 << 16); qa.z = h2 | (h3 << 16); qa.w = 0u;
        v4u ka; ka.x = (h1 ^ 0x8000u) | ((h2 ^ 0x8000u) << 16); ka.y = (h3 ^ 0x8000u) | (one << 16); ka.z = one | (one << 16); ka.w = 0u;
        const v4u z = {0u, 0u, 0u, 0u};
        bf16* qp = (bf16*)(F.ws + OFF_QAUG) + ((size_t)bh * SEQ + t) * 16; *(v4u*)qp = qa; *(v4u*)(qp + 8) = z;
        bf16* ksl = KF + (size_t)bh * SEQ * 80; *(v4u*)(ksl + ktile_off<80>(t, 8)) = ka; *(v4u*)(ksl + ktile_off<80>(t, 9)) = z; }
    __syncthreads();
}

__device__ __forceinline__ int fresh_tid() { int t = threadIdx.x; asm volatile("" : "+v"(t)); return t; }
namespace fa {
typedef float f32x16 __attribute__((ext_vector_type(16)));
typedef short s16x4 __attribute__((ext_vector_type(4)));
typedef short v4i16_t __attribute__((ext_vector_type(4)));
typedef LAS const char* lds_cptr;
constexpr int VSLOT = 8192, NSLOT = 4, IMPS = 129;
template <int DQK> struct Map { static constexpr int KS = DQK <= 64 ? 8192 : 12288, K = 0, V = NSLOT * KS, WS = V + NSLOT * VSLOT, IMP = WS + 8 * 256, SEL = IMP + 64 * IMPS * 4, END = SEL + 64 * 16; };
static_assert(Map<64>::END <= 131072 && Map<96>::IMP <= 131072, "attention LDS map");
__device__ __forceinline__ int crow(int r, int hi) { return (r & 3) + 8 * (r >> 2) + 4 * hi; }
__device__ __forceinline__ void glds16(const void* g, unsigned lds_base) {
    unsigned sv; asm volatile("s_mov_b32 %0, m0\n\ts_mov_b32 m0, %2\n\ts_nop 0\n\tglobal_load_lds_dwordx4 %1, off\n\ts_mov_b32 m0, %0" : "=&s"(sv) : "v"(g), "s"(lds_base) : "memory"); }
__device__ __forceinline__ s16x4 vtr(lds_cptr p) { return __builtin_bit_cast(s16x4, __builtin_amdgcn_ds_read_tr16_b64_v4i16((LAS v4i16_t*)p)); }
#define FA_MX3(a, b, c) __builtin_fmaxf(__builtin_fmaxf((a), (b)), (c))
#define FA_MFMA(a, b, c) __builtin_amdgcn_mfma_f32_32x32x16_bf16(a, b, c, 0, 0, 0)
__device__ __forceinline__ float rowmax(const f32x16& p0, const f32x16& p1) {
    float a = FA_MX3(p0[0], p0[1], p1[0]), b = FA_MX3(p0[2], p0[3], p1[1]); a = FA_MX3(a, p1[2], p1[3]);
#pragma unroll
    for (int r = 4; r < 16; r += 4) { a = FA_MX3(a, p0[r], p0[r + 1]); b = FA_MX3(b, p0[r + 2], p0[r + 3]); a = FA_MX3(a, p1[r], p1[r + 1]); b = FA_MX3(b, p1[r + 2], p1[r + 3]); }
    float m = __builtin_fmaxf(a, b); auto rr = __builtin_amdgcn_permlane32_swap(__float_as_uint(m), __float_as_uint(m), false, false);
    return __builtin_fmaxf(__uint_as_float(rr[0]), __uint_as_float(rr[1])); }
__device__ __forceinline__ float halfsum(float v) { auto rr = __builtin_amdgcn_permlane32_swap(__float_as_uint(v), __float_as_uint(v), false, false); return __uint_as_float(rr[0]) + __uint_as_float(rr[1]); }

struct PassArgs {
    const bf16* K; const bf16* V;
    int t_begin, t_end;
    int lo, hi;
    int lo_max, hi_min;
    int nomax;
};
__device__ __forceinline__ void wait_vm_bar(int n) {
    if (n == 0) asm volatile("s_waitcnt vmcnt(0) lgkmcnt(0)\n\ts_barrier" ::: "memory");
    else if (n == 1) asm volatile("s_waitcnt vmcnt(1) lgkmcnt(0)\n\ts_barrier" ::: "memory");
    else if (n == 2) asm volatile("s_waitcnt vmcnt(2) lgkmcnt(0)\n\ts_barrier" ::: "memory");
    else asm volatile("s_waitcnt vmcnt(3) lgkmcnt(0)\n\ts_barrier" ::: "memory");
}
template <int WSOFF> __device__ __forceinline__ void scale_rows(LAS char* shm, f32x16 (&o)[2], float f, int wid, int r32, int hi) {
    LAS float* wsf = (LAS float*)(shm + WSOFF) + wid * 64;
    if (hi == 0) wsf[r32] = f;
    asm volatile("s_waitcnt lgkmcnt(0)" ::: "memory");
#pragma unroll
    for (int r = 0; r < 16; ++r) { const float fr = wsf[crow(r, hi)]; o[0][r] *= fr; o[1][r] *= fr; }
    asm volatile("s_waitcnt lgkmcnt(0)" ::: "memory");
}
#ifndef FA_SKEW
#define FA_SKEW 0
#endif
constexpr float THR = 8.0f;
template <int DQK, int MODE, bool USE_SEL>
__device__ __forceinline__ void attn_pass(LAS char* shm, const bf16x8 (&qr)[DQK / 16], const PassArgs& pa, const unsigned (&sel)[4], f32x16 (&o)[2], float& m, float& l, float invl, int tok) {
    typedef Map<DQK> MP;
    const int tid = fresh_tid(), lane = tid & 63, r32 = lane & 31, hi = lane >> 5; const int wid = __builtin_amdgcn_readfirstlane(tid >> 6);
    constexpr int NCH = DQK / 8, ND = DQK / 16;
    const int nt = pa.t_end - pa.t_begin;
    const bool two_k = (wid + 8 < NCH);
    const int pt = (MODE == 1 ? 0 : 1) + 1 + (two_k ? 1 : 0);
    const bool skew = FA_SKEW && (MODE == 0) && (wid >= 4);
    const bf16* ksrc = pa.K + wid * 512 + lane * 8;
    const bf16* vsrc = pa.V + wid * 512 + lane * 8;
    const unsigned lds0 = (unsigned)(uintptr_t)shm;
#define FA_ISSUE(t_, slot_) do { const size_t ko_ = (size_t)(t_) * 64 * DQK; \
        glds16(ksrc + ko_, (unsigned)__builtin_amdgcn_readfirstlane(lds0 + MP::K + (slot_) * MP::KS + wid * 1024)); \
        if (two_k) glds16(ksrc + ko_ + 8 * 512, (unsigned)__builtin_amdgcn_readfirstlane(lds0 + MP::K + (slot_) * MP::KS + (wid + 8) * 1024)); \
        if (MODE != 1) glds16(vsrc + (size_t)(t_) * 4096, (unsigned)__builtin_amdgcn_readfirstlane(lds0 + MP::V + (slot_) * VSLOT + wid * 1024)); } while (0)
    if (nt <= 0) return;
    FA_ISSUE(pa.t_begin, 0); if (nt > 1) FA_ISSUE(pa.t_begin + 1, 1);
    const float NEG = -__builtin_inff();
    f32x16 p0, p1; v4u pw[4];
    p0 = f32x16{}; p1 = f32x16{};
    bf16x8 kf[2 * ND]; s16x4 vl[8], vh[8];
#define FA_LOADK(sl, D0A, D0B) do { const lds_cptr kp = (lds_cptr)shm + MP::K + (sl) * MP::KS + hi * 1024 + r32 * 16; \
        _Pragma("unroll") for (int d0 = (D0A); d0 < (D0B); ++d0) { kf[2 * d0] = *(const LAS bf16x8*)(kp + d0 * 2048); kf[2 * d0 + 1] = *(const LAS bf16x8*)(kp + d0 * 2048 + 512); } \
        __builtin_amdgcn_sched_barrier(0); } while (0)
#define FA_LOADV(sl) do { if (MODE != 1) { const lds_cptr vp = (lds_cptr)shm + MP::V + (sl) * VSLOT + ((lane >> 4) & 1) * 32 + (lane & 3) * 8 + (4 * hi + ((lane & 15) >> 2)) * 64; \
        _Pragma("unroll") for (int d0 = 0; d0 < 2; ++d0) _Pragma("unroll") for (int ks = 0; ks < 4; ++ks) { vl[d0 * 4 + ks] = vtr(vp + d0 * 4096 + ks * 1024); vh[d0 * 4 + ks] = vtr(vp + d0 * 4096 + ks * 1024 + 512); } \
        __builtin_amdgcn_sched_barrier(0); } } while (0)
#define FA_SEG_A(t) do { \
        f32x16 cin; float c_ = -m; \
        if (USE_SEL) { const unsigned w_ = (t) < 32 ? sel[0] : (t) < 64 ? sel[1] : (t) < 96 ? sel[2] : sel[3]; c_ = ((w_ >> ((t) & 31)) & 1u) ? -m : NEG; } \
        _Pragma("unroll") for (int r = 0; r < 16; ++r) cin[r] = c_; \
        _Pragma("unroll") for (int d0 = 0; d0 < ND; ++d0) { \
            if (d0 == 0) { p0 = FA_MFMA(kf[0], qr[0], cin); p1 = FA_MFMA(kf[1], qr[0], cin); } \
            else { p0 = FA_MFMA(kf[2 * d0], qr[d0], p0); p1 = FA_MFMA(kf[2 * d0 + 1], qr[d0], p1); } } \
        if (!(64 * (t) >= pa.lo_max && 64 * (t) + 63 <= pa.hi_min)) { \
            const int kb = 64 * (t) + 4 * hi; \
            _Pragma("unroll") for (int r = 0; r < 16; ++r) { const int kv = kb + (r & 3) + 8 * (r >> 2); \
                if (kv < pa.lo || kv > pa.hi) p0[r] = NEG; if (kv + 32 < pa.lo || kv + 32 > pa.hi) p1[r] = NEG; } } \
        __builtin_amdgcn_sched_barrier(0); \
    } while (0)
#define FA_SEG_B(t) do { \
        if (MODE != 2) { \
            float rm = 0.f; if (!pa.nomax) rm = rowmax(p0, p1); \
            if (!pa.nomax && __any(rm > THR)) { \
                const float dl = __builtin_fmaxf(rm, 0.f); m += dl; const float alpha = ex2(-dl); l *= alpha; \
                _Pragma("unroll") for (int r = 0; r < 16; ++r) { p0[r] -= dl; p1[r] -= dl; } \
                if (MODE == 0) scale_rows<MP::WS>(shm, o, alpha, wid, r32, hi); \
            } \
            float ls = 0.f; \
            _Pragma("unroll") for (int r = 0; r < 16; ++r) { p0[r] = ex2(p0[r]); p1[r] = ex2(p1[r]); ls += p0[r] + p1[r]; } \
            l += ls; \
        } else { \
            _Pragma("unroll") for (int r = 0; r < 16; ++r) { p0[r] = ex2(p0[r]) * invl; p1[r] = ex2(p1[r]) * invl; } \
            LAS unsigned* imp = (LAS unsigned*)(shm + MP::IMP) + tok * IMPS; \
            _Pragma("unroll") for (int half = 0; half < 2; ++half) \
            _Pragma("unroll") for (int g = 0; g < 4; ++g) { \
                const float x0 = half ? p1[4 * g] : p0[4 * g], x1 = half ? p1[4 * g + 1] : p0[4 * g + 1], x2 = half ? p1[4 * g + 2] : p0[4 * g + 2], x3 = half ? p1[4 * g + 3] : p0[4 * g + 3]; \
                const int jsel = 16 * (t) + 8 * half + 2 * g + hi; \
                const unsigned a = (unsigned)((32.f * ((x0 + x1) + x2) + 16.f * x3) * 2097152.f + 0.5f), c = (unsigned)(16.f * x3 * 2097152.f + 0.5f); \
                if (jsel < 128) __hip_atomic_fetch_add(imp + jsel, a, __ATOMIC_RELAXED, __HIP_MEMORY_SCOPE_WORKGROUP); \
                if (jsel + 1 < 128) __hip_atomic_fetch_add(imp + jsel + 1, c, __ATOMIC_RELAXED, __HIP_MEMORY_SCOPE_WORKGROUP); } \
        } \
        if (MODE != 1) { \
            pw[0] = (v4u){pk2(p0[0], p0[1]), pk2(p0[2], p0[3]), pk2(p0[4], p0[5]), pk2(p0[6], p0[7])}; \
            pw[1] = (v4u){pk2(p0[8], p0[9]), pk2(p0[10], p0[11]), pk2(p0[12], p0[13]), pk2(p0[14], p0[15])}; \
            pw[2] = (v4u){pk2(p1[0], p1[1]), pk2(p1[2], p1[3]), pk2(p1[4], p1[5]), pk2(p1[6], p1[7])}; \
            pw[3] = (v4u){pk2(p1[8], p1[9]), pk2(p1[10], p1[11]), pk2(p1[12], p1[13]), pk2(p1[14], p1[15])}; } \
        __builtin_amdgcn_sched_barrier(0); \
    } while (0)
#define FA_SEG_C() do { if (MODE != 1) { \
        _Pragma("unroll") for (int d0 = 0; d0 < 2; ++d0) \
        _Pragma("unroll") for (int ks = 0; ks < 4; ++ks) { \
            const s16x4 a_ = vl[d0 * 4 + ks], b_ = vh[d0 * 4 + ks]; \
            const bf16x8 vf = {a_[0], a_[1], a_[2], a_[3], b_[0], b_[1], b_[2], b_[3]}; \
            o[d0] = FA_MFMA(__builtin_bit_cast(bf16x8, pw[ks]), vf, o[d0]); } \
        __builtin_amdgcn_sched_barrier(0); } } while (0)
    int slot = 0, pslot = 0;
    for (int i = 0; i < nt; ++i) {
        const int t = pa.t_begin + i;
        wait_vm_bar((i + 1 < nt) ? pt : 0);
        if (i + 2 < nt) { const int s2 = (slot + 2) & 3; FA_ISSUE(t + 2, s2); }
        if (!skew) { FA_LOADK(slot, 0, ND); FA_SEG_A(t); FA_LOADV(slot); FA_SEG_B(t); FA_SEG_C(); }
        else { if (i > 0) { FA_LOADV(pslot); FA_SEG_B(t - 1); FA_LOADK(slot, 0, ND / 2); FA_SEG_C(); FA_LOADK(slot, ND / 2, ND); } else { FA_LOADK(slot, 0, ND); } FA_SEG_A(t); }
        pslot = slot; slot = (slot + 1) & 3;
    }
    if (skew) { FA_LOADV(pslot); FA_SEG_B(pa.t_end - 1); FA_SEG_C(); }
    asm volatile("s_waitcnt lgkmcnt(0)\n\ts_barrier" ::: "memory");
#undef FA_ISSUE
#undef FA_SEG_A
#undef FA_LOADK
#undef FA_LOADV
#undef FA_SEG_B
#undef FA_SEG_C
}
template <int DQK> __device__ __forceinline__ void write_o(LAS char* shm, const f32x16 (&o)[2], bf16* dst, int pitch, int wid, int lane) {
    typedef Map<DQK> MP;
    const int r32 = lane & 31, hi = lane >> 5;
    LAS bf16* stg = (LAS bf16*)(shm + (wid < 4 ? MP::K + 2 * MP::KS + wid * 4096 : MP::V + 2 * VSLOT + (wid - 4) * 4096));
#pragma unroll
    for (int r = 0; r < 16; ++r) { const int orow = crow(r, hi);
#pragma unroll
        for (int d0 = 0; d0 < 2; ++d0) stg[orow * 64 + d0 * 32 + r32] = (bf16)f2bf(o[d0][r]); }
    asm volatile("s_waitcnt lgkmcnt(0)" ::: "memory");
#pragma unroll
    for (int i = 0; i < 4; ++i) { const int row = i * 8 + (lane >> 3), ch = lane & 7; const v4u v = *(const LAS v4u*)(stg + row * 64 + ch * 8); *(v4u*)(dst + (size_t)row * pitch + ch * 8) = v; }
    asm volatile("s_waitcnt lgkmcnt(0)" ::: "memory");
}
template <int ND> __device__ __forceinline__ void load_q(bf16x8 (&qr)[ND], const bf16* qrow, int hi) {
#pragma unroll
    for (int d0 = 0; d0 < ND; ++d0) qr[d0] = *(const bf16x8*)(qrow + d0 * 16 + hi * 8);
}
template <int ND> __device__ __forceinline__ void mla_q_finish(bf16x8 (&qr)[ND], const float* gq, const float* c32, const float* s32, int t, int hi) {
    if constexpr (ND == 6) {
        float x[6][8]; float ss = 0.f;
#pragma unroll
        for (int d0 = 0; d0 < 6; ++d0) { const v4u w = __builtin_bit_cast(v4u, qr[d0]);
            x[d0][0] = bflo(w.x); x[d0][1] = bfhi(w.x); x[d0][2] = bflo(w.y); x[d0][3] = bfhi(w.y); x[d0][4] = bflo(w.z); x[d0][5] = bfhi(w.z); x[d0][6] = bflo(w.w); x[d0][7] = bfhi(w.w);
#pragma unroll
            for (int j = 0; j < 8; ++j) ss += x[d0][j] * x[d0][j]; }
        ss = halfsum(ss);
        const float rn = rsq(ss * (1.0f / 96.0f) + EPS);
#pragma unroll
        for (int d0 = 0; d0 < 6; ++d0) { const f32x4 g0 = *(const f32x4*)(gq + 16 * d0 + 8 * hi), g1 = *(const f32x4*)(gq + 16 * d0 + 8 * hi + 4);
#pragma unroll
            for (int j = 0; j < 4; ++j) { x[d0][j] *= rn * g0[j]; x[d0][4 + j] *= rn * g1[j]; } }
        const f32x4 c0 = *(const f32x4*)(c32 + (size_t)t * 16 + 8 * hi), c1 = *(const f32x4*)(c32 + (size_t)t * 16 + 8 * hi + 4), s0 = *(const f32x4*)(s32 + (size_t)t * 16 + 8 * hi), s1 = *(const f32x4*)(s32 + (size_t)t * 16 + 8 * hi + 4);
#pragma unroll
        for (int j = 0; j < 8; ++j) { const float c = j < 4 ? c0[j & 3] : c1[j & 3], sn = j < 4 ? s0[j & 3] : s1[j & 3]; const float a = x[4][j], bb = x[5][j]; x[4][j] = a * c - bb * sn; x[5][j] = bb * c + a * sn; }
#pragma unroll
        for (int d0 = 0; d0 < 6; ++d0) { v4u w; w.x = pk2(x[d0][0] * C2_96, x[d0][1] * C2_96); w.y = pk2(x[d0][2] * C2_96, x[d0][3] * C2_96); w.z = pk2(x[d0][4] * C2_96, x[d0][5] * C2_96); w.w = pk2(x[d0][6] * C2_96, x[d0][7] * C2_96); qr[d0] = __builtin_bit_cast(bf16x8, w); }
    }
}
template <int DQK> __device__ __forceinline__ void l1_unit(LAS char* shm, int bh, int qb, int t_first, int nomax, const bf16* Q, const bf16* K, const bf16* V, bf16* O, const float* gq, const float* c32, const float* s32, const bf16* qaug) {
    const int wid = __builtin_amdgcn_readfirstlane(fresh_tid() >> 6);
    const int b = bh >> 3, h = bh & 7, q0 = qb * 256;
    f32x16 o[2]; o[0] = f32x16{}; o[1] = f32x16{}; float m = 0.f, l = 0.f;
    { const int lane = fresh_tid() & 63, r32 = lane & 31, hi = lane >> 5; const int qpos = q0 + 32 * wid + r32; const size_t row = (size_t)b * SEQ + qpos;
      bf16x8 qr[DQK / 16]; load_q<DQK / 16>(qr, Q + (row * 8 + h) * DQK, hi);
      if (DQK == 80) qr[DQK / 16 - 1] = *(const bf16x8*)(qaug + ((size_t)bh * SEQ + qpos) * 16 + hi * 8);
      if (DQK == 96) mla_q_finish(qr, gq, c32, s32, qpos, hi);
      PassArgs pa; pa.K = K + (size_t)bh * SEQ * DQK; pa.V = V + (size_t)bh * SEQ * 64; pa.t_begin = t_first; pa.t_end = (q0 + 256) / 64; pa.nomax = nomax;
      pa.lo = 0; pa.hi = qpos; pa.lo_max = 0; pa.hi_min = q0 + 32 * wid;
      const unsigned sel[4] = {0u, 0u, 0u, 0u};
      attn_pass<DQK, 0, false>(shm, qr, pa, sel, o, m, l, 0.f, 0); }
    { const int lane = fresh_tid() & 63, r32 = lane & 31, hi = lane >> 5;
      const float lt = halfsum(l); scale_rows<Map<DQK>::WS>(shm, o, lt > 0.f ? 1.0f / lt : 0.f, wid, r32, hi);
      write_o<DQK>(shm, o, O + ((size_t)b * SEQ + q0 + 32 * wid) * 1024 + h * 64, 1024, wid, lane); }
}
__device__ __forceinline__ float gain_absmax(const float* g, int n, int lane) {
    float v = 0.f; for (int i = lane; i < n; i += 64) v = __builtin_fmaxf(v, __builtin_fabsf(g[i]));
#pragma unroll
    for (int o = 1; o < 64; o <<= 1) v = __builtin_fmaxf(v, __shfl_xor(v, o));
    return __builtin_bit_cast(float, __builtin_amdgcn_readfirstlane(__builtin_bit_cast(int, v)));
}
constexpr int CW_Q1 = 12288;
__device__ __forceinline__ void att1_phase(Frame& F) {
    LAS char* shm = (LAS char*)F.lds; unsigned char* ws = F.ws; unsigned* ctl = (unsigned*)(ws + OFF_CTL);
    const int lane0 = fresh_tid() & 63;
    const float bq = gain_absmax(F.in[33], 64, lane0), bk = gain_absmax(F.in[34], 64, lane0), mq = gain_absmax(F.in[39], 96, lane0), mk = gain_absmax(F.in[40], 96, lane0);
    const float Bf = C2_64 * 64.f * bq * bk * 1.02f, Bm = C2_96 * 96.f * mq * mk * 1.02f;
    const int nomax_f = Bf <= 40.f, nomax_m = Bm <= 40.f;
    const float thr = 2.f * Bf + 30.f;
    LAS int* slotw = (LAS int*)(shm + 130048);
    const int myq = (F.vcu * 8) / F.G;
    for (;;) {
        __syncthreads();
        if (threadIdx.x == 0) { int got = -1;
            for (int k = 0; k < 8 && got < 0; ++k) { const int q = (myq + k) & 7; const unsigned id = __hip_atomic_fetch_add(ctl + CW_Q1 + 64 * q, 1u, __ATOMIC_RELAXED, __HIP_MEMORY_SCOPE_AGENT); if (id < 128u) got = q * 128 + (int)id; }
            *slotw = got; }
        __syncthreads();
        const int u = *slotw; if (u < 0) break;
        const int q = u >> 7, id = u & 127, fox = id >> 6, bh = 2 * q + ((id >> 5) & 1), qb = 31 - (id & 31);
        if (!fox) l1_unit<96>(shm, bh, qb, 0, nomax_m, (const bf16*)(ws + OFF_QM), (const bf16*)(ws + OFF_KM), (const bf16*)(ws + OFF_VM), (bf16*)(ws + OFF_O1) + 512, F.in[39], (const float*)(ws + OFF_ROPE32C), (const float*)(ws + OFF_ROPE32S), nullptr);
        else {
            const float* dc = (const float*)(ws + OFF_DC2) + (size_t)bh * SEQ; const float lim = dc[qb * 256] + thr;
            int lo = 0, hi = 4 * qb;
            while (lo < hi) { const int mid = (lo + hi) >> 1; if (dc[64 * mid + 63] < lim) hi = mid; else lo = mid + 1; }
            l1_unit<80>(shm, bh, qb, lo, nomax_f, (const bf16*)(ws + OFF_QF), (const bf16*)(ws + OFF_KF), (const bf16*)(ws + OFF_VF), (bf16*)(ws + OFF_O1), nullptr, nullptr, nullptr, (const bf16*)(ws + OFF_QAUG));
        }
    }
}
__device__ __forceinline__ void l0_unit(Frame& F, LAS char* shm, int bhk, int tb, int nomax) {
    const int wid = __builtin_amdgcn_readfirstlane(fresh_tid() >> 6);
    unsigned char* ws = F.ws;
    const int b = bhk >> 1, hk = bhk & 1, g = wid >> 1, th = wid & 1, h = hk * 4 + g, t0 = tb * 64;
    const size_t kvofs = (size_t)bhk * SEQ * 64;
    const bf16* KS = (const bf16*)(ws + OFF_KV8 + 2 * SZ_KV) + kvofs; const bf16* VS = (const bf16*)(ws + OFF_KV8 + 3 * SZ_KV) + kvofs;
    const bf16* KW = (const bf16*)(ws + OFF_KV8 + 4 * SZ_KV) + kvofs; const bf16* VW = (const bf16*)(ws + OFF_KV8 + 5 * SZ_KV) + kvofs;
    const bf16* KB = (const bf16*)(ws + OFF_KV8 + 6 * SZ_KV) + kvofs; const bf16* VB = (const bf16*)(ws + OFF_KV8 + 7 * SZ_KV) + kvofs;
    const bf16* KCM = (const bf16*)(ws + OFF_KCMP) + (size_t)bhk * 512 * 64; const bf16* VCM = (const bf16*)(ws + OFF_VCMP) + (size_t)bhk * 512 * 64;
    bf16* QO = (bf16*)(ws + OFF_QO); const bf16* QC = (const bf16*)(ws + OFF_QC);
    LAS unsigned* IMP = (LAS unsigned*)(shm + Map<64>::IMP); LAS unsigned* SEL = (LAS unsigned*)(shm + Map<64>::SEL);
    const unsigned nosel[4] = {0u, 0u, 0u, 0u};
    f32x16 o[2]; bf16x8 qr[4]; PassArgs pa; float m, l, gate_c = 0.f; pa.nomax = nomax;
#define CTX() const int tid_ = fresh_tid(), lane = tid_ & 63, r32 = lane & 31, hi = lane >> 5; const int tok = 32 * th + r32, tq = t0 + tok; const size_t row = (size_t)b * SEQ + tq; (void)hi; (void)row; (void)tq; (void)tok; (void)lane
#define GATE(i) (((const float*)(ws + OFF_GATES))[row * 24 + h * 3 + (i)])
#define ACCP() f32x4* accp = (f32x4*)(ws + OFF_OACC) + (size_t)F.vcu * 4096 + wid * 512 + lane
#define ACC_AT(d0, g) accp[((d0) * 4 + (g)) * 64]
#define O4(d0, g) (f32x4){o[d0][4 * (g)], o[d0][4 * (g) + 1], o[d0][4 * (g) + 2], o[d0][4 * (g) + 3]}
    { CTX();
      for (int i = tid_; i < 64 * IMPS; i += 512) IMP[i] = 0u;
      load_q<4>(qr, QC + row * 512 + h * 64, hi);
      pa.K = KCM; pa.V = VCM; pa.t_begin = 0; pa.t_end = ((((t0 + 32) >> 4) + 1) + 63) >> 6;
      pa.lo = 0; pa.hi = (tq - 31) >> 4; pa.lo_max = 0; pa.hi_min = (t0 + 32 * th - 31) >> 4;
      o[0] = f32x16{}; o[1] = f32x16{}; m = 0.f; l = 0.f;
      gate_c = GATE(0);
      attn_pass<64, 1, false>(shm, qr, pa, nosel, o, m, l, 0.f, 0);
      const float lt = halfsum(l); const float invl = lt > 0.f ? 1.0f / lt : 0.f;
      attn_pass<64, 2, false>(shm, qr, pa, nosel, o, m, l, invl, tok); }
    { CTX(); ACCP();
      scale_rows<Map<64>::WS>(shm, o, gate_c, wid, r32, hi);
#pragma unroll
      for (int d0 = 0; d0 < 2; ++d0)
#pragma unroll
        for (int g4 = 0; g4 < 4; ++g4) ACC_AT(d0, g4) = O4(d0, g4); }
    { CTX(); const int cur = tb;
      const int j0 = lane, j1 = lane + 64;
      const bool f0 = (j0 == 0) || (j0 == cur) || (j0 == cur - 1), f1 = (j1 == cur) || (j1 == cur - 1);
      const unsigned long long lt_mask = (1ull << lane) - 1ull;
      for (int kg = 0; kg < 8; kg += 4) {
        int k0[4], k1[4]; unsigned T[4];
#pragma unroll
        for (int u = 0; u < 4; ++u) { const int tk = wid * 8 + kg + u;
            k0[u] = f0 ? 0x7fffffff : (j0 <= cur ? (int)IMP[tk * IMPS + j0] : -1); k1[u] = f1 ? 0x7fffffff : (j1 <= cur ? (int)IMP[tk * IMPS + j1] : -1); T[u] = 0u; }
        for (int bit = 28; bit >= 0; --bit) {
#pragma unroll
            for (int u = 0; u < 4; ++u) { const int cand = (int)(T[u] | (1u << bit));
                const int c = __builtin_popcountll(__ballot(k0[u] >= cand)) + __builtin_popcountll(__ballot(k1[u] >= cand));
                T[u] = c >= 16 ? (unsigned)cand : T[u]; }
        }
#pragma unroll
        for (int u = 0; u < 4; ++u) { const int tk = wid * 8 + kg + u;
            const int c0 = __builtin_popcountll(__ballot(k0[u] >= 0)) + __builtin_popcountll(__ballot(k1[u] >= 0));
            const int Tq = c0 >= 16 ? (int)T[u] : -1;
            const unsigned long long gt0 = __ballot(k0[u] > Tq), gt1 = __ballot(k1[u] > Tq), eq0 = __ballot(k0[u] == Tq), eq1 = __ballot(k1[u] == Tq);
            const int need = 16 - (__builtin_popcountll(gt0) + __builtin_popcountll(gt1));
            const int rk0 = __builtin_popcountll(eq0 & lt_mask), rk1 = __builtin_popcountll(eq0) + __builtin_popcountll(eq1 & lt_mask);
            const bool s0 = (k0[u] > Tq || (k0[u] == Tq && rk0 < need)) && j0 <= cur, s1 = (k1[u] > Tq || (k1[u] == Tq && rk1 < need)) && j1 <= cur;
            const unsigned long long b0 = __ballot(s0), b1 = __ballot(s1);
            if (lane == 0) { SEL[tk * 4 + 0] = (unsigned)b0; SEL[tk * 4 + 1] = (unsigned)(b0 >> 32); SEL[tk * 4 + 2] = (unsigned)b1; SEL[tk * 4 + 3] = (unsigned)(b1 >> 32); } }
      } }
    asm volatile("s_waitcnt lgkmcnt(0)\n\ts_barrier" ::: "memory");
    { CTX();
      unsigned sel[4]; sel[0] = SEL[tok * 4 + 0]; sel[1] = SEL[tok * 4 + 1]; sel[2] = SEL[tok * 4 + 2]; sel[3] = SEL[tok * 4 + 3];
      load_q<4>(qr, QO + row * 1024 + h * 64, hi);
      pa.K = KS; pa.V = VS; pa.t_begin = 0; pa.t_end = tb + 1; pa.lo = 0; pa.hi = tq; pa.lo_max = 0; pa.hi_min = t0 + 32 * th;
      o[0] = f32x16{}; o[1] = f32x16{}; m = 0.f; l = 0.f;
      gate_c = GATE(1);
      attn_pass<64, 0, true>(shm, qr, pa, sel, o, m, l, 0.f, 0); }
    { CTX(); ACCP();
      const float lt = halfsum(l); scale_rows<Map<64>::WS>(shm, o, lt > 0.f ? gate_c / lt : 0.f, wid, r32, hi);
#pragma unroll
      for (int d0 = 0; d0 < 2; ++d0)
#pragma unroll
        for (int g4 = 0; g4 < 4; ++g4) { const f32x4 a = ACC_AT(d0, g4); ACC_AT(d0, g4) = a + O4(d0, g4); } }
    { CTX();
      gate_c = GATE(2);
      pa.K = KW; pa.V = VW; pa.t_begin = tb > 8 ? tb - 8 : 0; pa.t_end = tb + 1; pa.lo = tq - 511; pa.hi = tq; pa.lo_max = t0 + 32 * th + 31 - 511; pa.hi_min = t0 + 32 * th;
      o[0] = f32x16{}; o[1] = f32x16{}; m = 0.f; l = 0.f;
      attn_pass<64, 0, false>(shm, qr, pa, nosel, o, m, l, 0.f, 0); }
    { CTX(); ACCP();
      const float lt = halfsum(l); scale_rows<Map<64>::WS>(shm, o, lt > 0.f ? gate_c / lt : 0.f, wid, r32, hi);
#pragma unroll
      for (int d0 = 0; d0 < 2; ++d0)
#pragma unroll
        for (int g4 = 0; g4 < 4; ++g4) { const f32x4 a = ACC_AT(d0, g4); o[d0][4 * g4] += a[0]; o[d0][4 * g4 + 1] += a[1]; o[d0][4 * g4 + 2] += a[2]; o[d0][4 * g4 + 3] += a[3]; }
      write_o<64>(shm, o, QO + ((size_t)b * SEQ + t0 + 32 * th) * 1024 + h * 64, 1024, wid, lane); }
    { CTX();
      load_q<4>(qr, QO + row * 1024 + 512 + h * 64, hi);
      pa.K = KB; pa.V = VB; pa.t_begin = tb > 2 ? tb - 2 : 0; pa.t_end = tb + 1; pa.lo = tq - 127; pa.hi = tq; pa.lo_max = t0 + 32 * th + 31 - 127; pa.hi_min = t0 + 32 * th;
      o[0] = f32x16{}; o[1] = f32x16{}; m = 0.f; l = 0.f;
      attn_pass<64, 0, false>(shm, qr, pa, nosel, o, m, l, 0.f, 0); }
    { CTX();
      const float lt = halfsum(l); const float sk = F.in[20][h] * LOG2E; const float M2 = __builtin_fmaxf(m, sk); const float a = ex2(m - M2); const float den = lt * a + ex2(sk - M2);
      scale_rows<Map<64>::WS>(shm, o, a / den, wid, r32, hi);
      write_o<64>(shm, o, QO + ((size_t)b * SEQ + t0 + 32 * th) * 1024 + 512 + h * 64, 1024, wid, lane); }
#undef CTX
#undef GATE
#undef ACCP
#undef ACC_AT
#undef O4
}
__device__ __forceinline__ void att0_phase(Frame& F) {
    LAS char* shm = (LAS char*)F.lds;
    const int bhk = F.vcu >> 6, s = F.vcu & 63; const int lane0 = fresh_tid() & 63;
    float gq = __builtin_fmaxf(gain_absmax(F.in[8], 64, lane0), gain_absmax(F.in[18], 64, lane0));
    float gk = __builtin_fmaxf(__builtin_fmaxf(gain_absmax(F.in[9], 64, lane0), gain_absmax(F.in[10], 64, lane0)), __builtin_fmaxf(gain_absmax(F.in[11], 64, lane0), gain_absmax(F.in[19], 64, lane0)));
    const int nomax = (C2_64 * 64.f * gq * gk * 1.02f) <= 40.f;
    for (int i = 0; i < 2; ++i) l0_unit(F, shm, bhk, i == 0 ? s : 127 - s, nomax);
}
}

__device__ __forceinline__ void refresh_frame(Frame& F) { const int t = fresh_tid(); F.tid = t; F.lane = t & 63; F.wave = __builtin_amdgcn_readfirstlane(t >> 6); }
constexpr int RING_BYTES = 131072, MISC_OFF = RING_BYTES + 320, INTAB_OFF = RING_BYTES + 1024, LDS_BYTES = 147456;
constexpr int NPHASE = 18;
struct Args { const float* in[46]; float* out; unsigned char* ws; int ph_lo, ph_hi; };

__global__ void __launch_bounds__(NWAVES * 64, 2) mega_fwd(Args args) {
    extern __shared__ __attribute__((aligned(16))) unsigned char lds[];
    Frame F;
    F.lds = (LAS unsigned char*)lds; F.tid = threadIdx.x; F.lane = F.tid & 63; F.wave = __builtin_amdgcn_readfirstlane(F.tid >> 6);
    F.G = gridDim.x; { const int bx = blockIdx.x; F.vcu = (F.G % 8 == 0) ? (bx % 8) * (F.G / 8) + bx / 8 : bx; }
    F.in = (InTab)(F.lds + INTAB_OFF); F.out = args.out; F.ws = args.ws;
    volatile LAS unsigned* MISC = (volatile LAS unsigned*)(F.lds + MISC_OFF);
    for (int u = F.tid; u < (LDS_BYTES - RING_BYTES) / 4; u += NWAVES * 64) ((LAS unsigned*)(F.lds + RING_BYTES))[u] = 0u;
    __syncthreads();
    { const __attribute__((address_space(4))) fptr_t* ka = (const __attribute__((address_space(4))) fptr_t*)__builtin_amdgcn_kernarg_segment_ptr();
      if (F.tid < 46) F.in[F.tid] = ka[F.tid]; }
    __syncthreads();
    unsigned* ctl = (unsigned*)(F.ws + OFF_CTL);
    XcdBarrier bar = xcd_barrier_post(ctl + 4096, MISC + 8);
    const int lo = args.ph_lo, hi = args.ph_hi;
    int vb = (int)blockIdx.x; bool xlocal = false;
#define IN(k) (refresh_frame(F), lo <= (k) && (k) < hi)
#define BOTH(k) (IN(k) && IN((k) + 1))
#define SEAM_G(k) do { if (BOTH(k)) { xcd_barrier(bar, true); } } while (0)
#define SEAM_L(k) do { if (BOTH(k)) xcd_barrier(bar, !xlocal); } while (0)
#define SEAM(k) SEAM_G(k)
#define GD_INIT() GemmDesc gd; gd.in = F.in; gd.ws = F.ws; gd.out = F.out; gd.ep = 0; gd.M = NTOK; gd.K = DM; gd.lda = DM; gd.N = DM; gd.A = nullptr; gd.Bt = nullptr; const int bx = vb; unsigned char* ws = F.ws
#define FFN_PHASES(p0_, fidx_, cfgb_, first_, last_) \
    if (IN(p0_)) { GD_INIT(); gd.A = (const bf16*)(ws + ((cfgb_) ? OFF_XBB : OFF_XBA)); gd.Bt = (const bf16*)(ws + OFF_WGU + (fidx_) * SZ_WGU); gd.N = 2 * FF; gd.ep = (cfgb_) ? 1 : 0; \
        gemm_phase<EPI_GATEUP>(F.lds, gd, F.G, bx); } \
    SEAM_L(p0_); \
    if (IN((p0_) + 1)) { GD_INIT(); gd.A = (const bf16*)(ws + ((cfgb_) ? OFF_ACTB : OFF_ACTA)); gd.Bt = (const bf16*)(ws + OFF_WD + (fidx_) * SZ_WD); gd.K = FF; gd.lda = FF; gd.ep = ((first_) ? 1 : 0) | ((cfgb_) ? 16 : 0) | ((last_) ? 32 : 0); \
        gemm_phase<EPI_RESID>(F.lds, gd, F.G, bx); } \
    SEAM_L((p0_) + 1)

    if (IN(0)) p0_prologue(F);
    SEAM(0);
    if (lo == 0 && hi > 1) {
        unsigned* bw = ctl + 4096; bool ok = (F.G == 256);
#pragma unroll
        for (unsigned j = 0; j < 16; ++j) { const unsigned c = xb_ld(&bw[XB_XCNT(j)]); ok = ok && (c == (j < 8u ? 32u : 0u)); }
        const unsigned rank = MISC[10];
        if (ok && bar.x < 8u && rank < 32u) { vb = (int)(rank * 8u + bar.x); xlocal = true; }
        vb = __builtin_amdgcn_readfirstlane(vb);
        F.vcu = (vb % 8) * (F.G / 8) + vb / 8;
    }
    if (IN(1)) { GD_INIT(); gd.A = (const bf16*)(ws + OFF_XBA); gd.Bt = (const bf16*)(ws + OFF_WGU); gd.N = 2 * FF;
        gemm_phase<EPI_GATEUP>(F.lds, gd, F.G, bx);
        const int nfull = (NTOK / 256) * (2 * FF / 256) - 5 * F.G;
        if (bx >= nfull) { refresh_frame(F); convert_mats(F, MATS_P1, (bx - nfull) * NWAVES + F.wave, (F.G - nfull) * NWAVES); } }
    SEAM_L(1);
    if (IN(2)) { GD_INIT(); gd.A = (const bf16*)(ws + OFF_ACTA); gd.Bt = (const bf16*)(ws + OFF_WD); gd.K = FF; gd.lda = FF; gd.ep = 1;
        gemm_phase<EPI_RESID>(F.lds, gd, F.G, bx); }
    SEAM_L(2);
    if (IN(3)) { GD_INIT(); gd.A = (const bf16*)(ws + OFF_XBA); gd.Bt = (const bf16*)(ws + OFF_WIN0); gd.N = 2048; gemm_phase<EPI_L0IN>(F.lds, gd, F.G, bx); }
    SEAM(3);
    if (IN(4)) {
        GD_INIT();
        for (int gi = 0; gi < 2; ++gi) {
            gd.A = (const bf16*)(ws + OFF_KV8 + gi * SZ_KV); gd.Bt = (const bf16*)(ws + (gi ? OFF_W1V : OFF_W1K)); gd.M = 2048; gd.N = 256; gd.K = 2048; gd.lda = 1024; gd.ep = gi;
            gemm_phase<EPI_CMP1>(F.lds, gd, F.G, (bx + gi * 128) % F.G);
        }
        bool has_unit = false;
        for (int i = 0; i < 2; ++i) { const int cb = (bx + i * 128) % F.G; pg8::StaticOrder S; S.init(2048, 256, F.G, cb); pg8::Unit u;
            for (int k = 0; S.next(k, u); ++k) { cmp2_tile(F, i, u.pm); has_unit = true; } }
        if (!has_unit) {
            const int b2 = bx < 8 ? 0 : (bx < 128 ? bx - 8 : bx - 16);
            refresh_frame(F); __syncthreads(); convert_mats(F, MATS_P4, b2 * NWAVES + F.wave, (F.G - 16) * NWAVES); __syncthreads();
            refresh_frame(F); gates_phase(F, b2 * NWAVES + F.wave, (F.G - 16) * NWAVES); }
    }
    SEAM(4);
    if (IN(5)) fa::att0_phase(F);
    SEAM(5);
    if (IN(6)) { GD_INIT(); gd.A = (const bf16*)(ws + OFF_QO); gd.Bt = (const bf16*)(ws + OFF_WOUT0); gd.ep = 4; gemm_phase<EPI_RESID>(F.lds, gd, F.G, bx); }
    SEAM_L(6);
    if (IN(7)) { GD_INIT(); gd.A = (const bf16*)(ws + OFF_XBA); gd.Bt = (const bf16*)(ws + OFF_WGU + SZ_WGU); gd.N = 2 * FF;
        gemm_phase<EPI_GATEUP>(F.lds, gd, F.G, bx);
        const int nfull = (NTOK / 256) * (2 * FF / 256) - 5 * F.G;
        if (MATS_P7 != 0u && bx >= nfull) { refresh_frame(F); convert_mats(F, MATS_P7, (bx - nfull) * NWAVES + F.wave, (F.G - nfull) * NWAVES); } }
    SEAM_L(7);
    if (IN(8)) { GD_INIT(); gd.A = (const bf16*)(ws + OFF_ACTA); gd.Bt = (const bf16*)(ws + OFF_WD + SZ_WD); gd.K = FF; gd.lda = FF; gd.ep = 8;
        gemm_phase<EPI_RESID>(F.lds, gd, F.G, bx); }
    SEAM_L(8);
    FFN_PHASES(9, 2, false, false, false);
    if (IN(11)) { GD_INIT(); gd.A = (const bf16*)(ws + OFF_XBA); gd.Bt = (const bf16*)(ws + OFF_WIN1); gd.N = 2048; gemm_phase<EPI_L1IN>(F.lds, gd, F.G, bx); }
    SEAM(11);
    if (IN(12)) {
        GD_INIT();
        gd.A = (const bf16*)(ws + OFF_CQ); gd.Bt = (const bf16*)(ws + OFF_WQB); gd.N = 768; gd.K = 256; gd.lda = 256;
        gemm_phase<EPI_QB>(F.lds, gd, F.G, bx);
        gd.A = (const bf16*)(ws + OFF_CKV); gd.Bt = (const bf16*)(ws + OFF_WKVB); gd.N = 1024; gd.K = 128; gd.lda = 128;
        if (bx < F.G - 16) gemm_phase<EPI_KVB>(F.lds, gd, F.G - 16, (bx + 48) % (F.G - 16));
        else { refresh_frame(F); fox_scan(F, bx - (F.G - 16)); }
    }
    SEAM(12);
    if (IN(14)) fa::att1_phase(F);
    SEAM(14);
    if (IN(15)) { GD_INIT(); gd.A = (const bf16*)(ws + OFF_O1); gd.Bt = (const bf16*)(ws + OFF_WOUT1); gd.ep = 2 | 4; gemm_phase<EPI_RESID>(F.lds, gd, F.G, bx); }
    SEAM_L(15);
    FFN_PHASES(16, 3, true, false, true);
#undef IN
#undef BOTH
#undef SEAM
#undef GD_INIT
#undef FFN_PHASES
}

extern "C" void kernel_launch(void* const* d_in, const int* in_sizes, int n_in, void* d_out, int out_size, void* d_ws, size_t ws_size, hipStream_t stream) {
    static int grid = 0;
    if (grid == 0) {
        if (n_in != 46 || in_sizes[0] != NTOK * DM || out_size != NTOK * DM || ws_size < WS_END) { fprintf(stderr, "kernel_launch: unexpected shapes (n_in %d, ws %zu)\n", n_in, ws_size); grid = -1; return; }
        int dev = 0, cus = 0, per_cu = 0;
        hipGetDevice(&dev); hipDeviceGetAttribute(&cus, hipDeviceAttributeMultiprocessorCount, dev);
        hipFuncSetAttribute((const void*)mega_fwd, hipFuncAttributeMaxDynamicSharedMemorySize, LDS_BYTES);
        hipOccupancyMaxActiveBlocksPerMultiprocessor(&per_cu, (const void*)mega_fwd, NWAVES * 64, LDS_BYTES);
        if (per_cu < 1) { fprintf(stderr, "kernel_launch: occupancy query says %d blocks per CU\n", per_cu); per_cu = 1; }
        (void)hipGetLastError();
        grid = cus;
        if (grid > cus * per_cu) grid = cus * per_cu;
    }
    if (grid < 0) return;
    hipMemsetAsync((char*)d_ws + OFF_CTL, 0, CTL_BYTES, stream);
    Args a{};
    for (int i = 0; i < 46; ++i) a.in[i] = (const float*)d_in[i];
    a.out = (float*)d_out; a.ws = (unsigned char*)d_ws; a.ph_lo = 0; a.ph_hi = NPHASE;
    void* kargs[] = {&a};
    hipError_t e = hipLaunchCooperativeKernel((const void*)mega_fwd, dim3(grid), dim3(NWAVES * 64), kargs, LDS_BYTES, stream);
    if (e != hipSuccess) fprintf(stderr, "kernel_launch: cooperative launch failed: %s (grid %d)\n", hipGetErrorString(e), grid);
}
```

Baseline: 1.903 ms.

## Rebalance phase work, add team barriers, half-unit compress GEMMs, vectorized residual epilogue

Bundles several unrelated changes into the persistent megakernel. It hoists gain and row-rstd loads out of epilogue loops, vectorizes the residual epilogue to 16-byte accesses, enables row permutation for residual GEMMs, and adds a half-tile GEMM so each block does its own compress-MLP stage 1 and 2 slice without the static-order loop. It also moves rope32 and compress-bias precompute into the phase-1 tail, shifts some weight conversions to phase 7, adds small team-scoped barriers for XCD-local seams, zero-inits the no-max attention MFMA, and peeks queue heads before atomic work stealing. The aim is to cut load imbalance and barrier cost, at the price of more complex synchronization with more room for correctness bugs.

```diff
diff --git a/kernel.hip b/kernel.hip
--- a/kernel.hip
+++ b/kernel.hip
@@ -114,7 +114,7 @@
 __device__ __forceinline__ float silu_f(float g) { return g * __builtin_amdgcn_rcpf(1.0f + ex2(-g * LOG2E)); }
 __device__ __forceinline__ v4u pack8(const f32x4 a, const f32x4 b) { v4u w; w.x = pk2(a[0], a[1]); w.y = pk2(a[2], a[3]); w.z = pk2(b[0], b[1]); w.w = pk2(b[2], b[3]); return w; }
 
-__device__ __forceinline__ void head_norm_rope(f32x4 (&v)[2][2], f32x4 (&w)[2][2], int mode, const GAS float* gain, const GAS float* cosT, const GAS float* sinT, int t, int fq) {
+__device__ __forceinline__ void head_norm_rope(f32x4 (&v)[2][2], f32x4 (&w)[2][2], int mode, const f32x4 (&gn)[2][2], const GAS float* cosT, const GAS float* sinT, int t, int fq) {
     if (mode == 0) return;
     float ss = 0.f;
 #pragma unroll
@@ -126,7 +126,7 @@
 #pragma unroll
     for (int bj = 0; bj < 2; ++bj)
 #pragma unroll
-        for (int n = 0; n < 2; ++n) { const f32x4 g = *(const GAS f32x4*)(gain + 32 * bj + 8 * fq + 4 * n); v[bj][n] = v[bj][n] * r * g; }
+        for (int n = 0; n < 2; ++n) v[bj][n] = v[bj][n] * r * gn[bj][n];
     if (mode == 2) {
 #pragma unroll
         for (int n = 0; n < 2; ++n) {
@@ -144,11 +144,14 @@
     const int rbase = u.pm * 256 + wr * 64 + fr;
     if constexpr (EPI == EPI_GATEUP) {
         const int col0 = u.pn * 128 + wc * 32 + 8 * fq;
+        float rsv[8];
+#pragma unroll
+        for (int i = 0; i < 8; ++i) rsv[i] = row_rstd16((const GAS float*)(g.ws + OFF_SSQ), rbase + (i >> 2) * 128 + (i & 3) * 16, 1.0f / 1024.0f);
 #pragma unroll
         for (int ai = 0; ai < 2; ++ai)
 #pragma unroll
             for (int m = 0; m < 4; ++m) {
-                const int r = rbase + ai * 128 + m * 16; const float rs = row_rstd16((const GAS float*)(g.ws + OFF_SSQ), r, 1.0f / 1024.0f);
+                const int r = rbase + ai * 128 + m * 16; const float rs = rsv[ai * 4 + m];
                 const float k1 = -rs * LOG2E, rs2 = rs * rs;
                 f32x4 a[2];
 #pragma unroll
@@ -168,19 +171,17 @@
             for (int m = 0; m < 4; ++m) {
                 const int r = rbase + ai * 128 + m * 16; float ss = 0.f;
 #pragma unroll
-                for (int bj = 0; bj < 2; ++bj)
-#pragma unroll
-                    for (int n = 0; n < 2; ++n) {
-                        const size_t off = (size_t)r * DM + u.pn * 256 + bj * 128 + wc * 32 + n * 16 + 4 * fq;
-                        f32x4 xo;
-                        if (first) xo = *(const GAS f32x4*)(xin32 + off);
-                        else { const v2u w = *(const GAS v2u*)(xsrc + off); xo = (f32x4){bflo(w.x), bfhi(w.x), bflo(w.y), bfhi(w.y)}; }
-                        const f32x4 xn = xo + acc[ai][bj][m][n] * alpha;
-                        if (last) *(GAS f32x4*)(xout + off) = xn;
-                        else { v2u w; w.x = pk2(xn[0], xn[1]); w.y = pk2(xn[2], xn[3]); *(GAS v2u*)(xb + off) = w;
-                            const f32x4 xq = {bflo(w.x), bfhi(w.x), bflo(w.y), bfhi(w.y)};
-                            ss += (xq[0] * xq[0] + xq[1] * xq[1]) + (xq[2] * xq[2] + xq[3] * xq[3]); }
-                    }
+                for (int bj = 0; bj < 2; ++bj) {
+                    const size_t off = (size_t)r * DM + u.pn * 256 + bj * 128 + wc * 32 + 8 * fq;
+                    f32x4 xo0, xo1;
+                    if (first) { xo0 = *(const GAS f32x4*)(xin32 + off); xo1 = *(const GAS f32x4*)(xin32 + off + 4); }
+                    else { const v4u w = *(const GAS v4u*)(xsrc + off); xo0 = (f32x4){bflo(w.x), bfhi(w.x), bflo(w.y), bfhi(w.y)}; xo1 = (f32x4){bflo(w.z), bfhi(w.z), bflo(w.w), bfhi(w.w)}; }
+                    const f32x4 xn0 = xo0 + acc[ai][bj][m][0] * alpha, xn1 = xo1 + acc[ai][bj][m][1] * alpha;
+                    if (last) { *(GAS f32x4*)(xout + off) = xn0; *(GAS f32x4*)(xout + off + 4) = xn1; }
+                    else { const v4u w = pack8(xn0, xn1); *(GAS v4u*)(xb + off) = w;
+                        const f32x4 q0 = {bflo(w.x), bfhi(w.x), bflo(w.y), bfhi(w.y)}, q1 = {bflo(w.z), bfhi(w.z), bflo(w.w), bfhi(w.w)};
+                        ss += ((q0[0] * q0[0] + q0[1] * q0[1]) + (q0[2] * q0[2] + q0[3] * q0[3])) + ((q1[0] * q1[0] + q1[1] * q1[1]) + (q1[2] * q1[2] + q1[3] * q1[3])); }
+                }
                 ss += __shfl_xor(ss, 16); ss += __shfl_xor(ss, 32);
                 if (!last && fq == 0) red[(wr * 128 + ai * 64 + m * 16 + fr) * 4 + wc] = ss;
             }
@@ -201,6 +202,11 @@
             dst = (GAS bf16*)(ws + OFF_KV8 + (size_t)tens * SZ_KV) + (size_t)hk * SEQ * 64; tokmajor = 0; pitch = 64; colofs = 0;
             if (isv || pn == 4) mode = 0; else { mode = 2; gain = (const GAS float*)((pn == 5) ? g.in[10] : (pn == 6) ? g.in[11] : g.in[19]); } }
         const GAS float* cosT = (const GAS float*)(ws + OFF_ROPE64C); const GAS float* sinT = (const GAS float*)(ws + OFF_ROPE64S);
+        f32x4 gn[2][2];
+#pragma unroll
+        for (int bj = 0; bj < 2; ++bj)
+#pragma unroll
+            for (int n = 0; n < 2; ++n) { gn[bj][n] = (f32x4){1.f, 1.f, 1.f, 1.f}; if (mode != 0) gn[bj][n] = *(const GAS f32x4*)(gain + 32 * bj + 8 * fq + 4 * n); }
 #pragma unroll
         for (int ai = 0; ai < 2; ++ai)
 #pragma unroll
@@ -212,7 +218,7 @@
                 for (int bj = 0; bj < 2; ++bj)
 #pragma unroll
                     for (int n = 0; n < 2; ++n) v[bj][n] = acc[ai][bj][m][n] * rs;
-                head_norm_rope(v, w, mode, gain, cosT, sinT, t, fq);
+                head_norm_rope(v, w, mode, gn, cosT, sinT, t, fq);
                 GAS bf16 *plo, *phi;
                 if (tokmajor) { plo = dst + (size_t)r * pitch + colofs + 8 * fq; phi = plo + 32; }
                 else if (pn == 4) { plo = dst + ((size_t)b * 2 * SEQ + t) * 64 + 8 * fq; phi = plo + 32; }
@@ -230,6 +236,11 @@
         if (pn < 6) {
             const int hh = wc, h = (pn & 1) * 4 + hh; const int which = pn >> 1;
             const GAS float* gain = (const GAS float*)(which == 0 ? g.in[33] : g.in[34]); const int mode = which == 2 ? 0 : 1; const float sc = which == 0 ? C2_64 : 1.f;
+            f32x4 gn[2][2];
+#pragma unroll
+            for (int bj = 0; bj < 2; ++bj)
+#pragma unroll
+                for (int n = 0; n < 2; ++n) { gn[bj][n] = (f32x4){1.f, 1.f, 1.f, 1.f}; if (mode != 0) gn[bj][n] = *(const GAS f32x4*)(gain + 32 * bj + 8 * fq + 4 * n); }
 #pragma unroll
             for (int ai = 0; ai < 2; ++ai)
 #pragma unroll
@@ -241,7 +252,7 @@
                     for (int bj = 0; bj < 2; ++bj)
 #pragma unroll
                         for (int n = 0; n < 2; ++n) v[bj][n] = acc[ai][bj][m][n] * rs;
-                    head_norm_rope(v, w, mode, gain, nullptr, nullptr, t, fq);
+                    head_norm_rope(v, w, mode, gn, nullptr, nullptr, t, fq);
                     GAS bf16 *plo, *phi;
                     if (which == 0) { plo = (GAS bf16*)(ws + OFF_QF) + ((size_t)r * 8 + h) * 80 + 8 * fq; phi = plo + 32; }
                     else if (which == 1) { GAS bf16* sl = (GAS bf16*)(ws + OFF_KF) + ((size_t)b * 8 + h) * SEQ * 80; plo = sl + ktile_off<80>(t, fq); phi = sl + ktile_off<80>(t, 4 + fq); }
@@ -350,7 +361,7 @@
 }
 
 template <int EPI> __device__ __forceinline__ void gemm_phase(LAS unsigned char* lds, const GemmDesc& g, int G, int cblk) {
-    constexpr bool PERM = (EPI != EPI_RESID);
+    constexpr bool PERM = true;
     using namespace pg8;
     int tid = threadIdx.x; asm volatile("" : "+v"(tid));
     const int wid = __builtin_amdgcn_readfirstlane(tid >> 6), lane = tid & 63, wr = wid >> 2, wc = wid & 3, fr = lane & 15, fq = lane >> 4;
@@ -428,6 +439,77 @@
     }
     PG8_WAIT_V(0);
     PG8_BAR;
+}
+
+template <int EPI> __device__ __forceinline__ void gemm_half_unit(LAS unsigned char* lds, const GemmDesc& g, int pm, int h, int pn) {
+    static_assert(EPI == EPI_GATEUP || EPI == EPI_CMP1, "half units: gate/up and compress layer 1");
+    using namespace pg8;
+    int tid = threadIdx.x; asm volatile("" : "+v"(tid));
+    const int wid = __builtin_amdgcn_readfirstlane(tid >> 6), lane = tid & 63, wr = wid >> 2, wc = wid & 3; int fr = lane & 15, fq = lane >> 4;
+    const int K = g.K, nt = K / BK, lda = g.lda;
+    unsigned voffA[2], voffB[2];
+#pragma unroll
+    for (int i = 0; i < 2; ++i) { int R, C; stage_rc(tid * 16 + i * 8192, R, C); const int Rb = (R & ~31) + perm32(R & 31);
+        voffA[i] = (unsigned)(R * lda + C) * 2u; voffB[i] = (unsigned)(Rb * K + C) * 2u; }
+    const size_t kstep = (size_t)(BK * 2);
+    const size_t hstepA = (size_t)HALF * lda * 2, hstepB = (size_t)HALF * K * 2;
+    const unsigned ldsw = (unsigned)wid * 1024u;
+    const int aoff = lds_byte(wr * 64 + fr, fq * 8), boff = lds_byte(wc * 32 + fr, fq * 8);
+    const char* cA = (const char*)g.A + (size_t)pm * 2 * hstepA + (size_t)h * hstepA; const char* cB = (const char*)g.Bt + (size_t)pn * 2 * hstepB;
+    f32x4 acc[2][4][2];
+#pragma unroll
+    for (int b = 0; b < 2; ++b)
+#pragma unroll
+        for (int m = 0; m < 4; ++m)
+#pragma unroll
+            for (int n = 0; n < 2; ++n) acc[b][m][n] = (f32x4){0.f, 0.f, 0.f, 0.f};
+    bf16x8 At[4][2], B0[2][2], B1[2][2];
+#define PG8H_MMA(bj, At, Bt) do { __builtin_amdgcn_s_setprio(1); _Pragma("unroll") for (int m = 0; m < 4; ++m) _Pragma("unroll") for (int n = 0; n < 2; ++n) _Pragma("unroll") for (int k = 0; k < 2; ++k) \
+        acc[bj][m][n] = __builtin_amdgcn_mfma_f32_16x16x32_bf16(Bt[n][k], At[m][k], acc[bj][m][n], 0, 0, 0); __builtin_amdgcn_s_setprio(0); } while (0)
+#define PG8H_FILL(b, tile) do { const char* b_ = cB + (size_t)(tile) * kstep; const char* a_ = cA + (size_t)(tile) * kstep; \
+        PG8_STAGE(PG8_SB(b, 0), b_, voffB); PG8_STAGE(PG8_SB(b, 1), b_ + hstepB, voffB); PG8_STAGE(PG8_SA(b, 0), a_, voffA); } while (0)
+#define PG8H_STEP(b, tnext) do { PG8_LDB(B0, b, 0); PG8_LDB(B1, b, 1); PG8_LDA(At, b, 0); PG8_WAIT_L(0); PG8_BAR; PG8_SCHED; \
+        if ((tnext) < nt) PG8H_FILL(b, tnext); \
+        PG8_SCHED; PG8H_MMA(0, At, B0); PG8H_MMA(1, At, B1); PG8_SCHED; \
+        if ((tnext) < nt) PG8_WAIT_V(6); else PG8_WAIT_V(0); \
+        PG8_BAR; PG8_SCHED; } while (0)
+    PG8H_FILL(0, 0); PG8H_FILL(1, 1);
+    PG8_WAIT_V(6); PG8_BAR;
+    for (int t = 0; t < nt; t += 2) { PG8H_STEP(0, t + 2); PG8H_STEP(1, t + 3); }
+#undef PG8H_STEP
+#undef PG8H_FILL
+#undef PG8H_MMA
+    asm volatile("" : "+v"(fr), "+v"(fq));
+    unsigned char* ws = g.ws; { unsigned long long w_ = (unsigned long long)ws; asm volatile("" : "+s"(w_)); ws = (unsigned char*)w_; }
+    const int rbase = pm * 256 + h * 128 + wr * 64 + fr;
+    if constexpr (EPI == EPI_GATEUP) {
+        const int col0 = pn * 128 + wc * 32 + 8 * fq;
+#pragma unroll
+        for (int m = 0; m < 4; ++m) {
+            const int r = rbase + m * 16; const float rs = row_rstd16((const GAS float*)(ws + OFF_SSQ), r, 1.0f / 1024.0f);
+            const float k1 = -rs * LOG2E, rs2 = rs * rs;
+            f32x4 a[2];
+#pragma unroll
+            for (int n = 0; n < 2; ++n) { const f32x4 ga = acc[0][m][n], ua = acc[1][m][n]; const f32x4 x = ga * k1, gu = ga * ua;
+                const f32x4 rc = {__builtin_amdgcn_rcpf(1.0f + ex2(x[0])), __builtin_amdgcn_rcpf(1.0f + ex2(x[1])), __builtin_amdgcn_rcpf(1.0f + ex2(x[2])), __builtin_amdgcn_rcpf(1.0f + ex2(x[3]))};
+                a[n] = gu * (rc * rs2); }
+            *(GAS v4u*)((GAS bf16*)(ws + ((g.ep & 1) ? OFF_ACTB : OFF_ACTA)) + (size_t)r * FF + col0) = pack8(a[0], a[1]);
+        }
+    } else {
+        const GAS float* bias = (const GAS float*)(ws + OFF_CBIAS) + g.ep * 256; GAS bf16* o0 = (GAS bf16*)(ws + OFF_HID) + (size_t)g.ep * 2048 * 256;
+#pragma unroll
+        for (int bj = 0; bj < 2; ++bj) {
+            const int col0 = bj * 128 + wc * 32 + 8 * fq; const f32x4 b0 = *(const GAS f32x4*)(bias + col0), b1 = *(const GAS f32x4*)(bias + col0 + 4);
+#pragma unroll
+            for (int m = 0; m < 4; ++m) {
+                const int r = rbase + m * 16; const f32x4 x0 = acc[bj][m][0] + b0, x1 = acc[bj][m][1] + b1;
+                const f32x4 y0 = {silu_f(x0[0]), silu_f(x0[1]), silu_f(x0[2]), silu_f(x0[3])}, y1 = {silu_f(x1[0]), silu_f(x1[1]), silu_f(x1[2]), silu_f(x1[3])};
+                *(GAS v4u*)(o0 + (size_t)r * 256 + col0) = pack8(y0, y1);
+            }
+        }
+    }
+    PG8_WAIT_V(0);
+    PG8_BAR;
 #undef PG8_SA
 #undef PG8_SB
 #undef PG8_STAGE
@@ -447,6 +529,8 @@
 #define XB_TOP      3328
 #define XB_TOPGEN   3392
 #define XCD_BAR_WORDS 3456
+#define XB_TSUB(t)  (3584 + 16 * (t))
+#define XB_TGEN(t)  (4608 + 16 * (t))
 #define XB_SPIN_CAP (1u << 23)
 __device__ __forceinline__ unsigned xb_ld(unsigned* p)              { return __hip_atomic_load(p, __ATOMIC_RELAXED, __HIP_MEMORY_SCOPE_AGENT); }
 __device__ __forceinline__ unsigned xb_add(unsigned* p, unsigned v) { return __hip_atomic_fetch_add(p, v, __ATOMIC_RELAXED, __HIP_MEMORY_SCOPE_AGENT); }
@@ -472,7 +556,7 @@
     }
     nloc = mine > 0u ? mine : 1u; nx = cnt > 0u ? cnt : 1u;
 }
-__device__ __forceinline__ void xcd_barrier(const XcdBarrier& b, bool global = true) {
+__device__ __forceinline__ void xcd_barrier(const XcdBarrier& b, bool global = true, int team = -1) {
     asm volatile("s_waitcnt vmcnt(0)" ::: "memory");
     __syncthreads();
     if (threadIdx.x == 0) {
@@ -480,6 +564,13 @@
         __builtin_amdgcn_s_waitcnt(0);
         unsigned nloc = b.st[0], nx = b.st[1];
         if (nloc == 0u) { xcd_barrier_complete(bar, b.x, nloc, nx); b.st[0] = nloc; b.st[1] = nx; }
+        if (!global && team >= 0) {
+            const unsigned old = xb_add(&bar[XB_TSUB(team)], 1u); const unsigned gen = old / 4u;
+            if (old + 1u == (gen + 1u) * 4u) xb_add(&bar[XB_TGEN(team)], 1u);
+            else XB_SPIN(xb_ld(&bar[XB_TGEN(team)]) == gen, bar);
+            asm volatile("buffer_inv sc0" ::: "memory");
+            asm volatile("s_waitcnt vmcnt(0)" ::: "memory");
+        } else {
         const unsigned old = xb_add(&bar[XB_XSUB(b.x)], 1u);
         const unsigned gen = old / nloc;
         if (!global) {
@@ -502,6 +593,7 @@
             __builtin_amdgcn_fence(__ATOMIC_ACQUIRE, "agent");
             asm volatile("s_waitcnt vmcnt(0)" ::: "memory");
         }
+        }
     }
     __syncthreads();
 }
@@ -601,8 +693,8 @@
 }
 constexpr unsigned MATS_P0 = (1u << 0) | (1u << 4) | (1u << 8);
 constexpr unsigned MATS_P1 = (1u << 9) | (1u << 10) | (1u << 15) | (1u << 16) | (1u << 17) | (1u << 18);
-constexpr unsigned MATS_P4 = (1u << 1) | (1u << 5) | (1u << 2) | (1u << 3) | (1u << 6) | (1u << 7) | (1u << 11) | (1u << 12) | (1u << 13) | (1u << 14);
-constexpr unsigned MATS_P7 = 0u;
+constexpr unsigned MATS_P4 = (1u << 1) | (1u << 5) | (1u << 2) | (1u << 6) | (1u << 11) | (1u << 13) | (1u << 14);
+constexpr unsigned MATS_P7 = (1u << 3) | (1u << 7) | (1u << 12);
 static_assert((MATS_P0 | MATS_P1 | MATS_P4 | MATS_P7) == (1u << NMAT) - 1u && (MATS_P0 & MATS_P1) == 0 && ((MATS_P0 | MATS_P1) & MATS_P4) == 0 && ((MATS_P0 | MATS_P1 | MATS_P4) & MATS_P7) == 0, "every matrix converted exactly once");
 __device__ __forceinline__ void p0_prologue(Frame& F) {
     const int gw = F.vcu * NWAVES + F.wave, NGW = F.G * NWAVES;
@@ -624,46 +716,63 @@
     { float* c64 = (float*)(F.ws + OFF_ROPE64C); float* s64 = (float*)(F.ws + OFF_ROPE64S); float* c32 = (float*)(F.ws + OFF_ROPE32C); float* s32 = (float*)(F.ws + OFF_ROPE32S);
       const int gt = F.vcu * 512 + F.tid, NT = F.G * 512;
       for (int e = gt; e < SEQ * 32; e += NT) { const int t = e >> 5, i = e & 31; const float inv = 1.0f / powf(10000.0f, (float)(2 * i) / 64.0f); const float ang = (float)t * inv; c64[e] = cosf(ang); s64[e] = sinf(ang); }
+      (void)c32; (void)s32; }
+}
+__device__ __forceinline__ void p1_extras(Frame& F, int idx, int n) {
+    { float* c32 = (float*)(F.ws + OFF_ROPE32C); float* s32 = (float*)(F.ws + OFF_ROPE32S);
+      const int gt = idx * 512 + F.tid, NT = n * 512;
       for (int e = gt; e < SEQ * 16; e += NT) { const int t = e >> 4, i = e & 15; const float inv = 1.0f / powf(10000.0f, (float)(2 * i) / 32.0f); const float ang = (float)t * inv; c32[e] = cosf(ang); s32[e] = sinf(ang); } }
-    if (F.vcu < 256) {
+    for (int v = idx; v < 256; v += n) {
         __syncthreads();
-        const int oi = 2 * F.vcu + (F.tid >> 8), kv = oi >> 8, n = oi & 255, kc = F.tid & 255; const float* pos = F.in[kv ? 13 : 12]; const float* w1 = F.in[kv ? 16 : 14];
+        const int oi = 2 * v + (F.tid >> 8), kv = oi >> 8, nn = oi & 255, kc = F.tid & 255; const float* pos = F.in[kv ? 13 : 12]; const float* w1 = F.in[kv ? 16 : 14];
         float s = 0.f;
 #pragma unroll
-        for (int k = 0; k < 8; ++k) s += pos[kc * 8 + k] * w1[(size_t)(kc * 8 + k) * 256 + n];
+        for (int k = 0; k < 8; ++k) s += pos[kc * 8 + k] * w1[(size_t)(kc * 8 + k) * 256 + nn];
         s = wave_sum(s);
         LAS float* red = (LAS float*)(F.lds);
         if (F.lane == 0) red[F.wave] = s;
         __syncthreads();
-        if (F.tid < 2) ((float*)(F.ws + OFF_CBIAS))[2 * F.vcu + F.tid] = (red[4 * F.tid] + red[4 * F.tid + 1]) + (red[4 * F.tid + 2] + red[4 * F.tid + 3]);
+        if (F.tid < 2) ((float*)(F.ws + OFF_CBIAS))[2 * v + F.tid] = (red[4 * F.tid] + red[4 * F.tid + 1]) + (red[4 * F.tid + 2] + red[4 * F.tid + 3]);
         __syncthreads();
     }
 }
 
-__device__ __forceinline__ void gates_phase(Frame& F, int gw, int NGW) {
+__device__ __forceinline__ void gates_phase(Frame& F, int gb, int NGB) {
     const int lane = F.lane, fr = lane & 15, fq = lane >> 4;
     const bf16* xb = (const bf16*)(F.ws + OFF_XBA); const bf16* wg = (const bf16*)(F.ws + OFF_WG); const GAS float* ssq = (const GAS float*)(F.ws + OFF_SSQ);
-    float* gates = (float*)(F.ws + OFF_GATES); const float* gb = F.in[7];
-    for (int task = gw; task < NTOK / 16; task += NGW) {
+    float* gates = (float*)(F.ws + OFF_GATES); const float* gb_ = F.in[7];
+    constexpr int WP = 2064;
+    for (int c = F.tid; c < 32 * 128; c += NWAVES * 64) { const int row = c >> 7, ch = c & 127; *(LAS v4u*)(F.lds + row * WP + ch * 16) = *(const v4u*)(wg + (size_t)row * DM + ch * 8); }
+    __syncthreads();
+    int wofs = fr * WP + fq * 16;
+    for (int task = gb * NWAVES + F.wave; task < NTOK / 16; task += NGB * NWAVES) {
         const int r0 = task * 16; f32x4 acc0 = {0.f, 0.f, 0.f, 0.f}, acc1 = {0.f, 0.f, 0.f, 0.f};
-        const bf16* ap = xb + (size_t)(r0 + fr) * DM + 8 * fq; const bf16* bp0 = wg + (size_t)fr * DM + 8 * fq; const bf16* bp1 = wg + (size_t)(16 + fr) * DM + 8 * fq;
-#pragma unroll 8
-        for (int k = 0; k < DM; k += 32) {
-            const bf16x8 a = *(const bf16x8*)(ap + k), b0 = *(const bf16x8*)(bp0 + k), b1 = *(const bf16x8*)(bp1 + k);
-            acc0 = __builtin_amdgcn_mfma_f32_16x16x32_bf16(a, b0, acc0, 0, 0, 0); acc1 = __builtin_amdgcn_mfma_f32_16x16x32_bf16(a, b1, acc1, 0, 0, 0);
+        const bf16* ap = xb + (size_t)(r0 + fr) * DM + 8 * fq;
+        asm volatile("" : "+v"(wofs));
+        const LAS unsigned char* w0 = F.lds + wofs; const LAS unsigned char* w1 = w0 + 16 * WP;
+#pragma unroll
+        for (int kh = 0; kh < 4; ++kh) {
+            bf16x8 a[8];
+#pragma unroll
+            for (int i = 0; i < 8; ++i) a[i] = *(const bf16x8*)(ap + (kh * 8 + i) * 32);
+#pragma unroll
+            for (int i = 0; i < 8; ++i) { const int k = (kh * 8 + i) * 32;
+                const bf16x8 b0 = *(const LAS bf16x8*)(w0 + k * 2), b1 = *(const LAS bf16x8*)(w1 + k * 2);
+                acc0 = __builtin_amdgcn_mfma_f32_16x16x32_bf16(a[i], b0, acc0, 0, 0, 0); acc1 = __builtin_amdgcn_mfma_f32_16x16x32_bf16(a[i], b1, acc1, 0, 0, 0); }
         }
 #pragma unroll
         for (int j = 0; j < 4; ++j) { const int r = r0 + 4 * fq + j; const float rs = row_rstd16(ssq, r, 1.0f / 1024.0f);
-            { const float z = acc0[j] * rs + gb[fr]; gates[(size_t)r * 24 + fr] = __builtin_amdgcn_rcpf(1.0f + ex2(-z * LOG2E)); }
-            if (fr < 8) { const float z = acc1[j] * rs + gb[16 + fr]; gates[(size_t)r * 24 + 16 + fr] = __builtin_amdgcn_rcpf(1.0f + ex2(-z * LOG2E)); } }
-    }
-}
-__device__ __forceinline__ void cmp2_tile(Frame& F, int kv, int pm) {
+            { const float z = acc0[j] * rs + gb_[fr]; gates[(size_t)r * 24 + fr] = __builtin_amdgcn_rcpf(1.0f + ex2(-z * LOG2E)); }
+            if (fr < 8) { const float z = acc1[j] * rs + gb_[16 + fr]; gates[(size_t)r * 24 + 16 + fr] = __builtin_amdgcn_rcpf(1.0f + ex2(-z * LOG2E)); } }
+    }
+    __syncthreads();
+}
+__device__ __forceinline__ void cmp2_tile(Frame& F, int kv, int pm, int h) {
     const int lane = F.lane, fr = lane & 15, fq = lane >> 4;
     const bf16* hid = (const bf16*)(F.ws + OFF_HID) + (size_t)kv * 2048 * 256; const bf16* w2 = (const bf16*)(F.ws + (kv ? OFF_W2V : OFF_W2K));
     bf16* out = (bf16*)(F.ws + (kv ? OFF_VCMP : OFF_KCMP)); const float* gain = F.in[9];
-    for (int rt = F.wave; rt < 16; rt += NWAVES) {
-        const int r0 = pm * 256 + rt * 16; f32x4 acc[4];
+    for (int rt = F.wave; rt < 8; rt += NWAVES) {
+        const int r0 = pm * 256 + h * 128 + rt * 16; f32x4 acc[4];
 #pragma unroll
         for (int c = 0; c < 4; ++c) acc[c] = (f32x4){0.f, 0.f, 0.f, 0.f};
         const bf16* ap = hid + (size_t)(r0 + fr) * 256 + 8 * fq;
@@ -796,10 +905,13 @@
 #define FA_SEG_A(t) do { \
         f32x16 cin; float c_ = -m; \
         if (USE_SEL) { const unsigned w_ = (t) < 32 ? sel[0] : (t) < 64 ? sel[1] : (t) < 96 ? sel[2] : sel[3]; c_ = ((w_ >> ((t) & 31)) & 1u) ? -m : NEG; } \
-        _Pragma("unroll") for (int r = 0; r < 16; ++r) cin[r] = c_; \
-        _Pragma("unroll") for (int d0 = 0; d0 < ND; ++d0) { \
-            if (d0 == 0) { p0 = FA_MFMA(kf[0], qr[0], cin); p1 = FA_MFMA(kf[1], qr[0], cin); } \
-            else { p0 = FA_MFMA(kf[2 * d0], qr[d0], p0); p1 = FA_MFMA(kf[2 * d0 + 1], qr[d0], p1); } } \
+        if (!USE_SEL && pa.nomax) {     \
+            const f32x16 zc = {0.f, 0.f, 0.f, 0.f, 0.f, 0.f, 0.f, 0.f, 0.f, 0.f, 0.f, 0.f, 0.f, 0.f, 0.f, 0.f}; \
+            p0 = FA_MFMA(kf[0], qr[0], zc); p1 = FA_MFMA(kf[1], qr[0], zc); \
+        } else { \
+            _Pragma("unroll") for (int r = 0; r < 16; ++r) cin[r] = c_; \
+            p0 = FA_MFMA(kf[0], qr[0], cin); p1 = FA_MFMA(kf[1], qr[0], cin); } \
+        _Pragma("unroll") for (int d0 = 1; d0 < ND; ++d0) { p0 = FA_MFMA(kf[2 * d0], qr[d0], p0); p1 = FA_MFMA(kf[2 * d0 + 1], qr[d0], p1); } \
         if (!(64 * (t) >= pa.lo_max && 64 * (t) + 63 <= pa.hi_min)) { \
             const int kb = 64 * (t) + 4 * hi; \
             _Pragma("unroll") for (int r = 0; r < 16; ++r) { const int kv = kb + (r & 3) + 8 * (r >> 2); \
@@ -933,7 +1045,14 @@
     for (;;) {
         __syncthreads();
         if (threadIdx.x == 0) { int got = -1;
-            for (int k = 0; k < 8 && got < 0; ++k) { const int q = (myq + k) & 7; const unsigned id = __hip_atomic_fetch_add(ctl + CW_Q1 + 64 * q, 1u, __ATOMIC_RELAXED, __HIP_MEMORY_SCOPE_AGENT); if (id < 128u) got = q * 128 + (int)id; }
+            { const unsigned id = __hip_atomic_fetch_add(ctl + CW_Q1 + 64 * myq, 1u, __ATOMIC_RELAXED, __HIP_MEMORY_SCOPE_AGENT); if (id < 128u) got = myq * 128 + (int)id; }
+            if (got < 0) {
+                unsigned hd[7];
+#pragma unroll
+                for (int k = 0; k < 7; ++k) hd[k] = xb_ld(ctl + CW_Q1 + 64 * ((myq + 1 + k) & 7));
+#pragma unroll
+                for (int k = 0; k < 7; ++k) if (got < 0 && hd[k] < 128u) { const int q = (myq + 1 + k) & 7; const unsigned id = __hip_atomic_fetch_add(ctl + CW_Q1 + 64 * q, 1u, __ATOMIC_RELAXED, __HIP_MEMORY_SCOPE_AGENT); if (id < 128u) got = q * 128 + (int)id; }
+            }
             *slotw = got; }
         __syncthreads();
         const int u = *slotw; if (u < 0) break;
@@ -1078,11 +1197,11 @@
     unsigned* ctl = (unsigned*)(F.ws + OFF_CTL);
     XcdBarrier bar = xcd_barrier_post(ctl + 4096, MISC + 8);
     const int lo = args.ph_lo, hi = args.ph_hi;
-    int vb = (int)blockIdx.x; bool xlocal = false;
+    int vb = (int)blockIdx.x; bool xlocal = false; int team = -1;
 #define IN(k) (refresh_frame(F), lo <= (k) && (k) < hi)
 #define BOTH(k) (IN(k) && IN((k) + 1))
 #define SEAM_G(k) do { if (BOTH(k)) { xcd_barrier(bar, true); } } while (0)
-#define SEAM_L(k) do { if (BOTH(k)) xcd_barrier(bar, !xlocal); } while (0)
+#define SEAM_L(k) do { if (BOTH(k)) xcd_barrier(bar, !xlocal, team); } while (0)
 #define SEAM(k) SEAM_G(k)
 #define GD_INIT() GemmDesc gd; gd.in = F.in; gd.ws = F.ws; gd.out = F.out; gd.ep = 0; gd.M = NTOK; gd.K = DM; gd.lda = DM; gd.N = DM; gd.A = nullptr; gd.Bt = nullptr; const int bx = vb; unsigned char* ws = F.ws
 #define FFN_PHASES(p0_, fidx_, cfgb_, first_, last_) \
@@ -1100,14 +1219,14 @@
 #pragma unroll
         for (unsigned j = 0; j < 16; ++j) { const unsigned c = xb_ld(&bw[XB_XCNT(j)]); ok = ok && (c == (j < 8u ? 32u : 0u)); }
         const unsigned rank = MISC[10];
-        if (ok && bar.x < 8u && rank < 32u) { vb = (int)(rank * 8u + bar.x); xlocal = true; }
+        if (ok && bar.x < 8u && rank < 32u) { vb = (int)(rank * 8u + bar.x); xlocal = true; team = (int)(bar.x * 8u + (rank & 7u)); }
         vb = __builtin_amdgcn_readfirstlane(vb);
         F.vcu = (vb % 8) * (F.G / 8) + vb / 8;
     }
     if (IN(1)) { GD_INIT(); gd.A = (const bf16*)(ws + OFF_XBA); gd.Bt = (const bf16*)(ws + OFF_WGU); gd.N = 2 * FF;
         gemm_phase<EPI_GATEUP>(F.lds, gd, F.G, bx);
         const int nfull = (NTOK / 256) * (2 * FF / 256) - 5 * F.G;
-        if (bx >= nfull) { refresh_frame(F); convert_mats(F, MATS_P1, (bx - nfull) * NWAVES + F.wave, (F.G - nfull) * NWAVES); } }
+        if (bx >= nfull) { refresh_frame(F); convert_mats(F, MATS_P1, (bx - nfull) * NWAVES + F.wave, (F.G - nfull) * NWAVES); refresh_frame(F); p1_extras(F, bx - nfull, F.G - nfull); } }
     SEAM_L(1);
     if (IN(2)) { GD_INIT(); gd.A = (const bf16*)(ws + OFF_ACTA); gd.Bt = (const bf16*)(ws + OFF_WD); gd.K = FF; gd.lda = FF; gd.ep = 1;
         gemm_phase<EPI_RESID>(F.lds, gd, F.G, bx); }
@@ -1116,17 +1235,15 @@
     SEAM(3);
     if (IN(4)) {
         GD_INIT();
-        for (int gi = 0; gi < 2; ++gi) {
+        const int gi = bx >> 7, lb = bx & 127;
+        if (lb < 16) {
             gd.A = (const bf16*)(ws + OFF_KV8 + gi * SZ_KV); gd.Bt = (const bf16*)(ws + (gi ? OFF_W1V : OFF_W1K)); gd.M = 2048; gd.N = 256; gd.K = 2048; gd.lda = 1024; gd.ep = gi;
-            gemm_phase<EPI_CMP1>(F.lds, gd, F.G, (bx + gi * 128) % F.G);
-        }
-        bool has_unit = false;
-        for (int i = 0; i < 2; ++i) { const int cb = (bx + i * 128) % F.G; pg8::StaticOrder S; S.init(2048, 256, F.G, cb); pg8::Unit u;
-            for (int k = 0; S.next(k, u); ++k) { cmp2_tile(F, i, u.pm); has_unit = true; } }
-        if (!has_unit) {
-            const int b2 = bx < 8 ? 0 : (bx < 128 ? bx - 8 : bx - 16);
-            refresh_frame(F); __syncthreads(); convert_mats(F, MATS_P4, b2 * NWAVES + F.wave, (F.G - 16) * NWAVES); __syncthreads();
-            refresh_frame(F); gates_phase(F, b2 * NWAVES + F.wave, (F.G - 16) * NWAVES); }
+            gemm_half_unit<EPI_CMP1>(F.lds, gd, lb & 7, lb >> 3, 0);
+            refresh_frame(F); cmp2_tile(F, gi, lb & 7, lb >> 3);
+        } else {
+            const int b2 = (lb - 16) + gi * 112;
+            refresh_frame(F); __syncthreads(); convert_mats(F, MATS_P4, b2 * NWAVES + F.wave, 224 * NWAVES); __syncthreads();
+            refresh_frame(F); gates_phase(F, b2, 224); }
     }
     SEAM(4);
     if (IN(5)) fa::att0_phase(F);
```

New measurement: 1.794 ms (median of 3 runs). -5.7%, faster.
